# Performance work log

Hardware: AMD Instinct MI355X
Metric: run time of the kernel (lower is better)

The kernel has to match this reference:

```python
"""Hybrid decoder trunk with parallel head groups (Hymba-style integration).

Each of DEPTH layers:
  x = x + W_out( concat_groups[ mLSTM(h), MoBA(h), NSA(h) ] ),  h = RMSNorm(x)
  x = x + W2( relu(W1 RMSNorm(x))^2 )
One combined input projection per layer feeds all head groups; its columns are
partitioned among the groups. All mixers are causal.
Input  x: (BATCH, SEQ, D_MODEL) float32.
Output  : (BATCH, SEQ, D_MODEL).
"""
import math
import jax, jax.numpy as jnp
from jax import lax
import numpy as np

D_MODEL = 1024
BATCH = 4
SEQ = 8192
DEPTH = 2

D_MIX = D_MODEL
HEAD_DIM = 64
M_WIDTH = D_MIX // 2
M_HEAD_DIM = 128
M_HEADS = M_WIDTH // M_HEAD_DIM
M_CHUNK = 64
CONV_W = 4
B_WIDTH = D_MIX // 4
B_HEADS = B_WIDTH // HEAD_DIM
MOBA_BLOCK = 256
MOBA_TOPK = 3
N_WIDTH = D_MIX // 4
N_HEADS = N_WIDTH // HEAD_DIM
CMP_LEN = 32
CMP_STRIDE = 16
CMP_HIDDEN = 128
SEL_BLOCK = 64
SEL_TOPK = 16
WINDOW = 512
Q_BLOCK = 64
D_FF = 4 * D_MODEL
ROPE_THETA = 500000.0
ROT_DIM = HEAD_DIM // 4
NORM_EPS = 1e-6
NEG = -1e30
BIG = 1e9

SPLITS = ((M_WIDTH,) * 4 + (M_HEADS, M_HEADS)
          + (B_WIDTH,) * 3
          + (N_WIDTH,) + (HEAD_DIM,) * 6
          + (3 * N_HEADS,))
D_IN = sum(SPLITS)
SPLIT_POINTS = tuple(int(v) for v in np.cumsum(SPLITS)[:-1])


def rmsnorm(x, g):
    xf = x.astype(jnp.float32)
    y = xf * lax.rsqrt(jnp.mean(xf * xf, axis=-1, keepdims=True) + NORM_EPS)
    return (y * g.astype(jnp.float32)).astype(x.dtype)


def partial_rope(x):
    S = x.shape[-2]
    half = ROT_DIM // 2
    inv_freq = jnp.exp(-math.log(ROPE_THETA) * jnp.arange(half, dtype=jnp.float32) * (2.0 / ROT_DIM))
    ang = jnp.arange(S, dtype=jnp.float32)[:, None] * inv_freq[None, :]
    cos, sin = jnp.cos(ang), jnp.sin(ang)
    x1, x2, rest = x[..., :half], x[..., half:ROT_DIM], x[..., ROT_DIM:]
    return jnp.concatenate([x1 * cos - x2 * sin, x2 * cos + x1 * sin, rest], axis=-1)


def causal_conv(x, w):
    S = x.shape[1]
    xp = jnp.pad(x, ((0, 0), (CONV_W - 1, 0), (0, 0)))
    return sum(xp[:, j:j + S] * w[j] for j in range(CONV_W))


def masked_softmax(s, mask):
    p = jax.nn.softmax(jnp.where(mask, s, NEG), axis=-1)
    return jnp.where(mask, p, 0.0)


def mlstm(q, k, v, o_pre, i_pre, f_pre, norm_g):
    """q,k,v,o_pre [B,S,M_WIDTH]; i_pre,f_pre [B,S,M_HEADS]  -> [B,S,M_WIDTH]"""
    B, S, _ = q.shape
    NC, L, H, D = S // M_CHUNK, M_CHUNK, M_HEADS, M_HEAD_DIM

    def to_chunks(t):
        return t.reshape(B, NC, L, H, D).transpose(1, 0, 3, 2, 4)

    qc, kc, vc = to_chunks(q), to_chunks(k) * (D ** -0.5), to_chunks(v)
    lf = jax.nn.log_sigmoid(f_pre).reshape(B, NC, L, H).transpose(1, 0, 3, 2)
    li = i_pre.reshape(B, NC, L, H).transpose(1, 0, 3, 2)
    causal = jnp.tril(jnp.ones((L, L), dtype=bool))

    def step(carry, xs):
        C, n, m = carry
        qt, kt, vt, lft, lit = xs
        b = jnp.cumsum(lft, axis=-1)
        dmat = jnp.where(causal, b[..., :, None] - b[..., None, :] + lit[..., None, :], -jnp.inf)
        inter = b + m[..., None]
        m_t = jnp.maximum(inter, jnp.max(dmat, axis=-1))
        w_intra = jnp.exp(dmat - m_t[..., None])
        w_prev = jnp.exp(inter - m_t)
        s = jnp.einsum('bhtd,bhsd->bhts', qt, kt) * w_intra
        num = jnp.einsum('bhts,bhse->bhte', s, vt) + w_prev[..., None] * jnp.einsum('bhtd,bhde->bhte', qt, C)
        den = jnp.sum(s, axis=-1) + w_prev * jnp.einsum('bhtd,bhd->bht', qt, n)
        h = num / jnp.maximum(jnp.abs(den), jnp.exp(-m_t))[..., None]
        b_last = b[..., -1]
        g = b_last[..., None] - b + lit
        m_new = jnp.maximum(b_last + m, jnp.max(g, axis=-1))
        a = jnp.exp(b_last + m - m_new)
        w_s = jnp.exp(g - m_new[..., None])
        C = a[..., None, None] * C + jnp.einsum('bhs,bhsd,bhse->bhde', w_s, kt, vt)
        n = a[..., None] * n + jnp.einsum('bhs,bhsd->bhd', w_s, kt)
        return (C, n, m_new), h

    init = (jnp.zeros((B, H, D, D), jnp.float32), jnp.zeros((B, H, D), jnp.float32),
            jnp.zeros((B, H), jnp.float32))
    _, h = lax.scan(step, init, (qc, kc, vc, lf, li))
    h = h.transpose(1, 0, 3, 2, 4).reshape(B, S, H, D)
    h = rmsnorm(h, norm_g.reshape(H, D)).reshape(B, S, M_WIDTH)
    return jax.nn.sigmoid(o_pre) * h


def moba(q, k, v, q_g, k_g):
    """MoBA block-sparse attention. q,k,v [B,S,B_WIDTH] -> [B,S,B_WIDTH]"""
    B, S, _ = q.shape
    H, D, BS = B_HEADS, HEAD_DIM, MOBA_BLOCK
    heads = lambda t: t.reshape(B, S, H, D).transpose(0, 2, 1, 3)
    q = partial_rope(rmsnorm(heads(q), q_g))
    k = partial_rope(rmsnorm(heads(k), k_g))
    v = heads(v)
    NB = -(-S // BS)
    pad = NB * BS - S
    kp = jnp.pad(k, ((0, 0), (0, 0), (0, pad), (0, 0)))
    vp = jnp.pad(v, ((0, 0), (0, 0), (0, pad), (0, 0)))
    kb = kp.reshape(B, H, NB, BS, D)
    vb = vp.reshape(B, H, NB, BS, D)
    kmean = jnp.mean(kb, axis=3)
    topk = min(MOBA_TOPK, NB)
    scale = D ** -0.5
    gather = jax.vmap(jax.vmap(lambda blocks, idx: blocks[idx]))

    def block(j):
        t0 = j * Q_BLOCK
        tq = t0 + jnp.arange(Q_BLOCK)
        qj = lax.dynamic_slice_in_dim(q, t0, Q_BLOCK, axis=2)
        own = t0 // BS
        gs = jnp.einsum('bhqd,bhnd->bhqn', qj, kmean)
        gs = jnp.where(jnp.arange(NB) < own, gs, NEG)
        _, idx = lax.top_k(gs, topk)
        gk, gv = gather(kb, idx), gather(vb, idx)
        s_sel = jnp.einsum('bhqd,bhqrkd->bhqrk', qj, gk) * scale
        s_sel = jnp.where((jnp.arange(topk) < own)[:, None], s_sel, NEG).reshape(B, H, Q_BLOCK, topk * BS)
        ko = lax.dynamic_slice_in_dim(kp, own * BS, BS, axis=2)
        vo = lax.dynamic_slice_in_dim(vp, own * BS, BS, axis=2)
        s_own = jnp.einsum('bhqd,bhkd->bhqk', qj, ko) * scale
        s_own = jnp.where(own * BS + jnp.arange(BS)[None, :] <= tq[:, None], s_own, NEG)
        p = jax.nn.softmax(jnp.concatenate([s_sel, s_own], axis=-1), axis=-1)
        p_sel = p[..., :topk * BS].reshape(B, H, Q_BLOCK, topk, BS)
        p_own = p[..., topk * BS:]
        return (jnp.einsum('bhqrk,bhqrkd->bhqd', p_sel, gv)
                + jnp.einsum('bhqk,bhkd->bhqd', p_own, vo))

    out = lax.map(block, jnp.arange(S // Q_BLOCK))
    return out.transpose(1, 0, 3, 2, 4).reshape(B, S, B_WIDTH)


def nsa(q, kc, vc, ks, vs, kw, vw, g_pre, q_g, k_g, pe, w1, w2):
    """Native sparse attention. q [B,S,N_WIDTH]; k*/v* [B,S,HEAD_DIM]; g_pre [B,S,3*N_HEADS]"""
    B, S, _ = q.shape
    H, D = N_HEADS, HEAD_DIM
    scale = D ** -0.5
    q = rmsnorm(q.reshape(B, S, H, D), q_g).transpose(0, 2, 1, 3)
    qr = partial_rope(q)
    ks = partial_rope(rmsnorm(ks, k_g[1]))
    kw = partial_rope(rmsnorm(kw, k_g[2]))

    n_sub = CMP_LEN // CMP_STRIDE
    Nc = S // CMP_STRIDE - n_sub + 1

    def compress(t, pe_, w1_, w2_):
        c = t.reshape(B, S // CMP_STRIDE, CMP_STRIDE, D)
        blocks = jnp.concatenate([c[:, r:Nc + r] for r in range(n_sub)], axis=2) + pe_
        hid = jax.nn.silu(blocks.reshape(B, Nc, CMP_LEN * D) @ w1_)
        return hid @ w2_

    Kc = rmsnorm(compress(kc, pe[0], w1[0], w2[0]), k_g[0])
    Vc = compress(vc, pe[1], w1[1], w2[1])
    c_end = jnp.arange(Nc) * CMP_STRIDE + CMP_LEN - 1

    Nsel = S // SEL_BLOCK
    c_start = np.arange(Nc) * CMP_STRIDE
    s_start = np.arange(Nsel) * SEL_BLOCK
    overlap = jnp.asarray(((c_start[:, None] < s_start[None, :] + SEL_BLOCK)
                           & (c_start[:, None] + CMP_LEN > s_start[None, :])).astype(np.float32))
    ksb = ks.reshape(B, Nsel, SEL_BLOCK, D)
    vsb = vs.reshape(B, Nsel, SEL_BLOCK, D)
    ksel = min(SEL_TOPK, Nsel)
    gather_b = jax.vmap(lambda blocks, idx: blocks[idx])
    kw_pad = jnp.pad(kw, ((0, 0), (WINDOW, 0), (0, 0)))
    vw_pad = jnp.pad(vw, ((0, 0), (WINDOW, 0), (0, 0)))
    gates = jax.nn.sigmoid(g_pre).reshape(B, S, 3, H)

    def block(j):
        t0 = j * Q_BLOCK
        tq = t0 + jnp.arange(Q_BLOCK)
        qj = lax.dynamic_slice_in_dim(q, t0, Q_BLOCK, axis=2)
        qrj = lax.dynamic_slice_in_dim(qr, t0, Q_BLOCK, axis=2)
        s_c = jnp.einsum('bhqd,bcd->bhqc', qj, Kc) * scale
        p_c = masked_softmax(s_c, c_end[None, :] <= tq[:, None])
        o_c = jnp.einsum('bhqc,bcd->bhqd', p_c, Vc)
        imp = jnp.einsum('bhqc,cn->bqn', p_c, overlap)
        blk_q = tq // SEL_BLOCK
        jn = jnp.arange(Nsel)
        causal_blk = jn[None, :] <= blk_q[:, None]
        forced = causal_blk & ((jn[None, :] == 0) | (jn[None, :] >= blk_q[:, None] - 1))
        imp = jnp.where(forced, BIG, jnp.where(causal_blk, imp, NEG))
        _, sidx = lax.top_k(imp, ksel)
        gk, gv = gather_b(ksb, sidx), gather_b(vsb, sidx)
        pos = sidx[..., None] * SEL_BLOCK + jnp.arange(SEL_BLOCK)
        mask_s = (pos <= tq[None, :, None, None])[:, None]
        s_s = jnp.where(mask_s, jnp.einsum('bhqd,bqrkd->bhqrk', qrj, gk) * scale, NEG)
        p_s = jax.nn.softmax(s_s.reshape(B, H, Q_BLOCK, ksel * SEL_BLOCK), axis=-1)
        o_s = jnp.einsum('bhqrk,bqrkd->bhqd', p_s.reshape(B, H, Q_BLOCK, ksel, SEL_BLOCK), gv)
        kwj = lax.dynamic_slice_in_dim(kw_pad, t0, WINDOW + Q_BLOCK, axis=1)
        vwj = lax.dynamic_slice_in_dim(vw_pad, t0, WINDOW + Q_BLOCK, axis=1)
        posw = t0 - WINDOW + jnp.arange(WINDOW + Q_BLOCK)
        mask_w = ((posw[None, :] <= tq[:, None]) & (posw[None, :] > tq[:, None] - WINDOW)
                  & (posw[None, :] >= 0))
        s_w = jnp.where(mask_w, jnp.einsum('bhqd,bkd->bhqk', qrj, kwj) * scale, NEG)
        o_w = jnp.einsum('bhqk,bkd->bhqd', jax.nn.softmax(s_w, axis=-1), vwj)
        gj = lax.dynamic_slice_in_dim(gates, t0, Q_BLOCK, axis=1).transpose(0, 2, 3, 1)[..., None]
        return gj[:, 0] * o_c + gj[:, 1] * o_s + gj[:, 2] * o_w

    out = lax.map(block, jnp.arange(S // Q_BLOCK))
    return out.transpose(1, 0, 3, 2, 4).reshape(B, S, N_WIDTH)


def setup_inputs(seed: int = 0) -> dict:
    key = jax.random.key(seed)
    ks = jax.random.split(key, 20)
    nrm = lambda k, shape, s: jax.random.normal(k, shape, jnp.float32) * s
    L = DEPTH
    b_i = nrm(ks[2], (L, M_HEADS), 0.1)
    b_f = jnp.linspace(3.0, 6.0, M_HEADS, dtype=jnp.float32)[None, :] + nrm(ks[3], (L, M_HEADS), 0.1)
    return {
        "x": nrm(ks[0], (BATCH, SEQ, D_MODEL), 1.0),
        "w_in": nrm(ks[1], (L, D_MODEL, D_IN), D_MODEL ** -0.5),
        "b_if": jnp.concatenate([b_i, b_f], axis=-1),
        "conv_qk": nrm(ks[4], (L, CONV_W, 2 * M_WIDTH), CONV_W ** -0.5),
        "m_norm": 1.0 + nrm(ks[5], (L, M_WIDTH), 0.02),
        "moba_qk_norm": 1.0 + nrm(ks[6], (L, 2, HEAD_DIM), 0.02),
        "nsa_q_norm": 1.0 + nrm(ks[7], (L, HEAD_DIM), 0.02),
        "nsa_k_norm": 1.0 + nrm(ks[8], (L, 3, HEAD_DIM), 0.02),
        "cmp_pe": nrm(ks[9], (L, 2, CMP_LEN, HEAD_DIM), 0.02),
        "cmp_w1": nrm(ks[10], (L, 2, CMP_LEN * HEAD_DIM, CMP_HIDDEN), (CMP_LEN * HEAD_DIM) ** -0.5),
        "cmp_w2": nrm(ks[11], (L, 2, CMP_HIDDEN, HEAD_DIM), CMP_HIDDEN ** -0.5),
        "w_out": nrm(ks[12], (L, D_MIX, D_MODEL), D_MIX ** -0.5),
        "norm_mix": 1.0 + nrm(ks[13], (L, D_MODEL), 0.02),
        "norm_ffn": 1.0 + nrm(ks[14], (L, D_MODEL), 0.02),
        "w_ff1": nrm(ks[15], (L, D_MODEL, D_FF), D_MODEL ** -0.5),
        "w_ff2": nrm(ks[16], (L, D_FF, D_MODEL), D_FF ** -0.5),
    }


def reference(x, w_in, b_if, conv_qk, m_norm, moba_qk_norm, nsa_q_norm, nsa_k_norm,
              cmp_pe, cmp_w1, cmp_w2, w_out, norm_mix, norm_ffn, w_ff1, w_ff2):
    for l in range(DEPTH):
        h = rmsnorm(x, norm_mix[l])
        proj = jnp.einsum('bsd,de->bse', h, w_in[l]).astype(jnp.float32)
        (m_q, m_k, m_v, m_o, m_i, m_f, b_q, b_k, b_v,
         n_q, n_kc, n_vc, n_ks, n_vs, n_kw, n_vw, n_g) = jnp.split(proj, SPLIT_POINTS, axis=-1)
        qk = jax.nn.silu(causal_conv(jnp.concatenate([m_q, m_k], axis=-1), conv_qk[l]))
        gif = jnp.concatenate([m_i, m_f], axis=-1) + b_if[l]
        y_m = mlstm(qk[..., :M_WIDTH], qk[..., M_WIDTH:], m_v, m_o,
                    gif[..., :M_HEADS], gif[..., M_HEADS:], m_norm[l])
        y_b = moba(b_q, b_k, b_v, moba_qk_norm[l, 0], moba_qk_norm[l, 1])
        y_n = nsa(n_q, n_kc, n_vc, n_ks, n_vs, n_kw, n_vw, n_g, nsa_q_norm[l], nsa_k_norm[l],
                  cmp_pe[l], cmp_w1[l], cmp_w2[l])
        mix = jnp.concatenate([y_m, y_b, y_n], axis=-1).astype(x.dtype)
        x = x + jnp.einsum('bse,ed->bsd', mix, w_out[l])
        h = rmsnorm(x, norm_ffn[l])
        u = jnp.square(jax.nn.relu(jnp.einsum('bsd,df->bsf', h, w_ff1[l])))
        x = x + jnp.einsum('bsf,fd->bsd', u, w_ff2[l])
    return x
```

## Files before the change

kernel.hip:

```cpp
#include <hip/hip_runtime.h>
#include <hip/hip_cooperative_groups.h>
#include <cstdio>
#include <cstdint>
namespace cg = cooperative_groups;
namespace pg8 {
#define PG8_LAS __attribute__((address_space(3)))
typedef unsigned short bf16_t;
typedef short bf16x8 __attribute__((ext_vector_type(8)));
typedef float f32x4 __attribute__((ext_vector_type(4)));
typedef unsigned u32x4 __attribute__((ext_vector_type(4)));
constexpr int BM = 256, BK = 64, HALF = 128, HTB = HALF * BK * 2  , STAGE_BYTES = 8 * HTB, NXCD = 8, WGM = 8;

__host__ __device__ __forceinline__ int lds_byte(int r, int c) { const int st = (r >> 4) * 2 + (c >> 5), rr = r & 15, cc = c & 31, ob = rr * 64 + cc * 2; return st * 1024 + (ob ^ (((ob >> 9) & 1) << 5)); }
__host__ __device__ __forceinline__ void stage_rc(int b, int& R, int& C) { const int st = b / 1024, sb = b % 1024, swz = sb ^ (((sb >> 9) & 1) << 5); R = (st >> 1) * 16 + swz / 64; C = (st & 1) * 32 + (swz % 64) / 2; }
__host__ __device__ __forceinline__ int perm32(int rho) { const int n = rho >> 4, i = rho & 15; return 8 * (i >> 2) + 4 * n + (i & 3); }

struct Unit { int pm, pn; };
struct Gemm { const bf16_t* A; const bf16_t* Bt; int M, N, K; };

struct StaticOrder {
    int nM, nN, nwg, G, c;
    __host__ __device__ void init(int M, int N, int G_, int c_) { nM = M / BM; nN = N / BM; nwg = nM * nN; G = G_; c = c_; }
    __host__ __device__ bool next(int i, Unit& u) const {
        const long L = (long)i * G + c; if (L >= nwg) return false;
        int wgid = (int)L; { const int q = nwg / NXCD, r = nwg % NXCD, xcd = wgid % NXCD, off = wgid / NXCD; wgid = (xcd < r ? xcd * (q + 1) : r * (q + 1) + (xcd - r) * q) + off; }
        const int nig = WGM * nN, gid = wgid / nig, fm = gid * WGM, gsz = (nM - fm) < WGM ? (nM - fm) : WGM;
        u.pm = fm + ((wgid % nig) % gsz); u.pn = (wgid % nig) / gsz; return true;
    }
    __device__ __forceinline__ void a_ready(const Unit&) const {}
    __device__ __forceinline__ void done(const Unit&) const {}
};

__device__ __forceinline__ unsigned f2bf_u(float f) { unsigned u = __builtin_bit_cast(unsigned, f); return (u + 0x7fffu + ((u >> 16) & 1u)) >> 16; }
__device__ __forceinline__ unsigned pk2bf(float lo, float hi) { return f2bf_u(lo) | (f2bf_u(hi) << 16); }

__device__ __forceinline__ unsigned cvtpk_bf16(float lo, float hi) { typedef float f2_ __attribute__((ext_vector_type(2))); typedef __bf16 b2_ __attribute__((ext_vector_type(2)));
    f2_ v = {lo, hi}; b2_ b = __builtin_convertvector(v, b2_); return __builtin_bit_cast(unsigned, b); }
__device__ __forceinline__ float swz_xor16(float v) { return __uint_as_float((unsigned)__builtin_amdgcn_ds_swizzle((int)__float_as_uint(v), 0x1F | (16 << 10))); }
__device__ __forceinline__ float half_sum(float v) { auto rr = __builtin_amdgcn_permlane32_swap(__float_as_uint(v), __float_as_uint(v), false, false); return __uint_as_float(rr[0]) + __uint_as_float(rr[1]); }
__device__ __forceinline__ float row_rstd(const unsigned long long* ssq, int row) { return __builtin_amdgcn_rsqf((float)ssq[row] * (1.0f / (1048576.0f * 1024.0f)) + 1e-6f); }

struct EpiProj {
    static constexpr bool PERM = true, AFTER_DRAIN = false;
    bf16_t* O; int ldc; float* gates; int gate0; const unsigned long long* ssp;
    __device__ __forceinline__ void operator()(const f32x4 (&acc)[2][2][4][2], const Unit& u, int wr, int wc, int fr, int fq) const {
        const int row0 = u.pm * BM + wr * 64 + fr; const int col0 = u.pn * BM + wc * 32 + 8 * fq;
        float rsv[2][4];
#pragma unroll
        for (int ai = 0; ai < 2; ++ai)
#pragma unroll
            for (int m = 0; m < 4; ++m) rsv[ai][m] = row_rstd(ssp, row0 + ai * HALF + m * 16);
#pragma unroll
        for (int ai = 0; ai < 2; ++ai)
#pragma unroll
            for (int m = 0; m < 4; ++m) { const int row = row0 + ai * HALF + m * 16; bf16_t* rowp = O + (size_t)row * ldc + col0; const float rs = rsv[ai][m];
#pragma unroll
                for (int bj = 0; bj < 2; ++bj) { const f32x4 v0 = acc[ai][bj][m][0] * rs, v1 = acc[ai][bj][m][1] * rs;
                    u32x4 w; w.x = cvtpk_bf16(v0[0], v0[1]); w.y = cvtpk_bf16(v0[2], v0[3]); w.z = cvtpk_bf16(v1[0], v1[1]); w.w = cvtpk_bf16(v1[2], v1[3]);
                    *(u32x4*)(rowp + bj * HALF) = w;
                    const int c = col0 + bj * HALF - gate0;
                    if (c >= 0 && c < 32) { float* g = gates + (size_t)row * 32 + c; *(f32x4*)g = v0; *(f32x4*)(g + 4) = v1; } } }
    }
};
struct EpiRelu2 {
    static constexpr bool PERM = true, AFTER_DRAIN = false;
    bf16_t* O; int ldc; const unsigned long long* ssp;
    __device__ __forceinline__ void operator()(const f32x4 (&acc)[2][2][4][2], const Unit& u, int wr, int wc, int fr, int fq) const {
        const int row0 = u.pm * BM + wr * 64 + fr; const int col0 = u.pn * BM + wc * 32 + 8 * fq;
        float rsv[2][4];
#pragma unroll
        for (int ai = 0; ai < 2; ++ai)
#pragma unroll
            for (int m = 0; m < 4; ++m) rsv[ai][m] = row_rstd(ssp, row0 + ai * HALF + m * 16);
#pragma unroll
        for (int ai = 0; ai < 2; ++ai)
#pragma unroll
            for (int m = 0; m < 4; ++m) { const int row = row0 + ai * HALF + m * 16; bf16_t* rowp = O + (size_t)row * ldc + col0; const float rs = rsv[ai][m];
#pragma unroll
                for (int bj = 0; bj < 2; ++bj) { f32x4 v0 = acc[ai][bj][m][0] * rs, v1 = acc[ai][bj][m][1] * rs;
#pragma unroll
                    for (int e = 0; e < 4; ++e) { float a = v0[e] > 0.f ? v0[e] : 0.f; v0[e] = a * a; float b = v1[e] > 0.f ? v1[e] : 0.f; v1[e] = b * b; }
                    u32x4 w; w.x = cvtpk_bf16(v0[0], v0[1]); w.y = cvtpk_bf16(v0[2], v0[3]); w.z = cvtpk_bf16(v1[0], v1[1]); w.w = cvtpk_bf16(v1[2], v1[3]);
                    *(u32x4*)(rowp + bj * HALF) = w; } }
    }
};
struct EpiResid {
    static constexpr bool PERM = false, AFTER_DRAIN = false;
    const float* base; float* out; int ldc; bf16_t* xb; unsigned long long* ssp;
    __device__ __forceinline__ void operator()(const f32x4 (&acc)[2][2][4][2], const Unit& u, int wr, int wc, int fr, int fq) const {
        const int row0 = u.pm * BM + wr * 64 + fr; const int col0 = u.pn * BM + wc * 32 + 4 * fq;
#pragma unroll
        for (int ai = 0; ai < 2; ++ai)
#pragma unroll
            for (int m = 0; m < 4; ++m) { const int row = row0 + ai * HALF + m * 16; const size_t off = (size_t)row * ldc + col0; float ss = 0.f;
#pragma unroll
                for (int bj = 0; bj < 2; ++bj)
#pragma unroll
                    for (int n = 0; n < 2; ++n) { const size_t o = off + bj * HALF + n * 16; const f32x4 b = *(const f32x4*)(base + o); const f32x4 v = b + acc[ai][bj][m][n]; *(f32x4*)(out + o) = v;
                        if (xb) { ss += (v[0] * v[0] + v[1] * v[1]) + (v[2] * v[2] + v[3] * v[3]); typedef unsigned u32x2_ __attribute__((ext_vector_type(2)));
                            u32x2_ w; w.x = cvtpk_bf16(v[0], v[1]); w.y = cvtpk_bf16(v[2], v[3]); *(u32x2_*)(xb + o) = w; } }
                if (xb) { ss += swz_xor16(ss); ss = half_sum(ss); if (fq == 0) atomicAdd(ssp + row, (unsigned long long)(ss * 1048576.0f + 0.5f)); } }
    }
};

struct EpiAny {
    static constexpr bool AFTER_DRAIN = false;
    int kind; bool perm;
    bf16_t* O; int ldc; float* gates; int gate0; const float* base; float* out; bf16_t* xb; unsigned long long* ssp;
    __device__ __forceinline__ void operator()(const f32x4 (&acc)[2][2][4][2], const Unit& u, int wr, int wc, int fr, int fq) const {
        if (kind == 0) { EpiProj e{O, ldc, gates, gate0, ssp}; e(acc, u, wr, wc, fr, fq); }
        else if (kind == 1) { EpiRelu2 e{O, ldc, ssp}; e(acc, u, wr, wc, fr, fq); }
        else { EpiResid e{base, out, ldc, xb, ssp}; e(acc, u, wr, wc, fr, fq); }
    }
};
template <class Epi, class Sched, bool ALIGN_EPI = false, bool SP2 = false>
__device__ __forceinline__ void gemm_phase(PG8_LAS unsigned char* lds, const Gemm g, const Sched& S, const Epi& E, const int tid) {
    const int wid = __builtin_amdgcn_readfirstlane(tid >> 6), lane = tid & 63, wr = wid >> 2, wc = wid & 3, fr = lane & 15, fq = lane >> 4;
    const int K = g.K, nt = K / BK;
    unsigned voffA[2], voffB[2];
#pragma unroll
    for (int i = 0; i < 2; ++i) { int R, C; stage_rc(tid * 16 + i * 8192, R, C); const int Rb = E.perm ? ((R & ~31) + perm32(R & 31)) : R;
        voffA[i] = (unsigned)(R * K + C) * 2u; voffB[i] = (unsigned)(Rb * K + C) * 2u; }
    const size_t kstep = (size_t)(BK * 2);
    const size_t hstep = (size_t)HALF * K * 2;
    const size_t tstep = 2 * hstep;
    const unsigned ldsw = (unsigned)wid * 1024u;
    const int aoff = lds_byte(wr * 64 + fr, fq * 8), boff = lds_byte(wc * 32 + fr, fq * 8);
#define PG8_SA(b, h) (((b) * 2 + (h)) * HTB)
#define PG8_SB(b, h) ((4 + (b) * 2 + (h)) * HTB)
#define PG8_STAGE(bufoff, gbase, voff) do { _Pragma("unroll") for (int _i = 0; _i < 2; ++_i) \
        __builtin_amdgcn_global_load_lds((const unsigned*)((const char*)(gbase) + (voff)[_i]), (PG8_LAS unsigned*)(lds + (bufoff) + ldsw + _i * 8192), 16, 0, 0); } while (0)
#define PG8_LDA(dst, b, h) do { _Pragma("unroll") for (int m = 0; m < 4; ++m) _Pragma("unroll") for (int k = 0; k < 2; ++k) dst[m][k] = *(const PG8_LAS bf16x8*)(lds + PG8_SA(b, h) + aoff + m * 2048 + k * 1024); } while (0)
#define PG8_LDB(dst, b, h) do { _Pragma("unroll") for (int n = 0; n < 2; ++n) _Pragma("unroll") for (int k = 0; k < 2; ++k) dst[n][k] = *(const PG8_LAS bf16x8*)(lds + PG8_SB(b, h) + boff + n * 2048 + k * 1024); } while (0)
#define PG8_MMA(ai, bj, At, Bt) do { __builtin_amdgcn_s_setprio(1); _Pragma("unroll") for (int m = 0; m < 4; ++m) _Pragma("unroll") for (int n = 0; n < 2; ++n) _Pragma("unroll") for (int k = 0; k < 2; ++k) \
        acc[ai][bj][m][n] = __builtin_amdgcn_mfma_f32_16x16x32_bf16(Bt[n][k], At[m][k], acc[ai][bj][m][n], 0, 0, 0); __builtin_amdgcn_s_setprio(0); } while (0)
#define PG8_WAIT_V(n) asm volatile("s_waitcnt vmcnt(" #n ")" ::: "memory")
#define PG8_WAIT_L(n) asm volatile("s_waitcnt lgkmcnt(" #n ")" ::: "memory")
#define PG8_BAR __builtin_amdgcn_s_barrier()
#define PG8_SCHED __builtin_amdgcn_sched_barrier(0)
    Unit cur, nxt; int ui = 0;
    if (!S.next(0, cur)) return;
    f32x4 acc[2][2][4][2];
#pragma unroll
    for (int a = 0; a < 2; ++a)
#pragma unroll
        for (int b = 0; b < 2; ++b)
#pragma unroll
            for (int m = 0; m < 4; ++m)
#pragma unroll
                for (int n = 0; n < 2; ++n) acc[a][b][m][n] = (f32x4){0.f, 0.f, 0.f, 0.f};
    bf16x8 At[4][2], B0[2][2], B1[2][2];
    const char* cA = (const char*)g.A + (size_t)cur.pm * tstep; const char* cB = (const char*)g.Bt + (size_t)cur.pn * tstep;
    S.a_ready(cur);
    if constexpr (SP2) {
        PG8_STAGE(PG8_SB(0, 0), cB, voffB); PG8_STAGE(PG8_SB(0, 1), cB + hstep, voffB); PG8_STAGE(PG8_SA(0, 0), cA, voffA); PG8_STAGE(PG8_SA(0, 1), cA + hstep, voffA);
        if (wr == 1) PG8_BAR;
        PG8_WAIT_V(2); PG8_BAR;
        PG8_STAGE(PG8_SB(1, 0), cB + kstep, voffB); PG8_STAGE(PG8_SA(1, 0), cA + kstep, voffA); PG8_STAGE(PG8_SB(1, 1), cB + hstep + kstep, voffB);
        PG8_WAIT_V(6); PG8_BAR;
    } else {
        PG8_STAGE(PG8_SB(0, 0), cB, voffB); PG8_STAGE(PG8_SA(0, 0), cA, voffA); PG8_STAGE(PG8_SB(0, 1), cB + hstep, voffB); PG8_STAGE(PG8_SA(0, 1), cA + hstep, voffA);
        if (wr == 1) PG8_BAR;
        PG8_WAIT_V(4); PG8_BAR;
        PG8_STAGE(PG8_SB(1, 0), cB + kstep, voffB); PG8_STAGE(PG8_SA(1, 0), cA + kstep, voffA); PG8_STAGE(PG8_SB(1, 1), cB + hstep + kstep, voffB);
        PG8_WAIT_V(6); PG8_BAR;
    }
    for (;;) {
        const bool has_next = S.next(ui + 1, nxt);
        const char* nA = has_next ? (const char*)g.A + (size_t)nxt.pm * tstep : cA; const char* nB = has_next ? (const char*)g.Bt + (size_t)nxt.pn * tstep : cB;
        for (int t = 0; t < nt; t += 2) {
            const bool last = (t == nt - 2);
            const char* a1 = cA + (size_t)(t + 1) * kstep;
            const char* a2 = last ? nA : cA + (size_t)(t + 2) * kstep; const char* b2 = last ? nB : cB + (size_t)(t + 2) * kstep;
            const char* a3 = a2 + kstep; const char* b3 = b2 + kstep;
            if (last && has_next) S.a_ready(nxt);
            if constexpr (SP2) {
            PG8_LDB(B0, 0, 0); PG8_LDB(B1, 0, 1); PG8_SCHED; PG8_LDA(At, 0, 0); PG8_STAGE(PG8_SA(1, 1), a1 + hstep, voffA);
            PG8_WAIT_V(8); PG8_WAIT_L(0); PG8_BAR; PG8_MMA(0, 0, At, B0); PG8_MMA(0, 1, At, B1); PG8_BAR; PG8_SCHED;
            PG8_LDA(At, 0, 1); PG8_STAGE(PG8_SB(0, 0), b2, voffB); PG8_STAGE(PG8_SB(0, 1), b2 + hstep, voffB); PG8_STAGE(PG8_SA(0, 0), a2, voffA);
            PG8_WAIT_V(8); PG8_WAIT_L(0); PG8_BAR; PG8_MMA(1, 0, At, B0); PG8_MMA(1, 1, At, B1); PG8_BAR; PG8_SCHED;
            PG8_LDB(B0, 1, 0); PG8_LDB(B1, 1, 1); PG8_SCHED; PG8_LDA(At, 1, 0); PG8_STAGE(PG8_SA(0, 1), a2 + hstep, voffA);
            PG8_WAIT_V(8); PG8_WAIT_L(0); PG8_BAR; PG8_MMA(0, 0, At, B0); PG8_MMA(0, 1, At, B1); PG8_BAR; PG8_SCHED;
            PG8_LDA(At, 1, 1); PG8_STAGE(PG8_SB(1, 0), b3, voffB); PG8_STAGE(PG8_SB(1, 1), b3 + hstep, voffB); PG8_STAGE(PG8_SA(1, 0), a3, voffA);
            PG8_WAIT_V(8); PG8_WAIT_L(0); PG8_BAR; PG8_MMA(1, 0, At, B0); PG8_MMA(1, 1, At, B1); PG8_BAR; PG8_SCHED;
            } else {
            PG8_LDB(B0, 0, 0); PG8_SCHED; PG8_LDA(At, 0, 0); PG8_STAGE(PG8_SA(1, 1), a1 + hstep, voffA);
            PG8_WAIT_L(8); PG8_BAR; PG8_WAIT_L(0); PG8_MMA(0, 0, At, B0); PG8_BAR; PG8_SCHED;
            PG8_LDB(B1, 0, 1); PG8_STAGE(PG8_SB(0, 0), b2, voffB);
            PG8_BAR; PG8_WAIT_L(0); PG8_MMA(0, 1, At, B1); PG8_BAR;
            PG8_LDA(At, 0, 1); PG8_STAGE(PG8_SA(0, 0), a2, voffA);
            PG8_BAR; PG8_WAIT_L(0); PG8_MMA(1, 0, At, B0); PG8_BAR; PG8_SCHED;
            PG8_STAGE(PG8_SB(0, 1), b2 + hstep, voffB);
            PG8_WAIT_V(6); PG8_BAR; PG8_MMA(1, 1, At, B1); PG8_BAR;
            PG8_LDB(B0, 1, 0); PG8_SCHED; PG8_LDA(At, 1, 0); PG8_STAGE(PG8_SA(0, 1), a2 + hstep, voffA);
            PG8_WAIT_L(8); PG8_BAR; PG8_WAIT_L(0); PG8_MMA(0, 0, At, B0); PG8_BAR; PG8_SCHED;
            PG8_LDB(B1, 1, 1); PG8_STAGE(PG8_SB(1, 0), b3, voffB);
            PG8_BAR; PG8_WAIT_L(0); PG8_MMA(0, 1, At, B1); PG8_BAR;
            PG8_LDA(At, 1, 1); PG8_STAGE(PG8_SA(1, 0), a3, voffA);
            PG8_BAR; PG8_WAIT_L(0); PG8_MMA(1, 0, At, B0); PG8_BAR; PG8_SCHED;
            PG8_STAGE(PG8_SB(1, 1), b3 + hstep, voffB);
            PG8_WAIT_V(6); PG8_BAR; PG8_MMA(1, 1, At, B1); PG8_BAR;
            }
        }
        if constexpr (ALIGN_EPI) { if (wr == 0) PG8_BAR; }
        if constexpr (!Epi::AFTER_DRAIN) { E(acc, cur, wr, wc, fr, fq); S.done(cur); }
        if (!has_next) break;
#pragma unroll
        for (int a = 0; a < 2; ++a)
#pragma unroll
            for (int b = 0; b < 2; ++b)
#pragma unroll
                for (int m = 0; m < 4; ++m)
#pragma unroll
                    for (int n = 0; n < 2; ++n) acc[a][b][m][n] = (f32x4){0.f, 0.f, 0.f, 0.f};
        cur = nxt; cA = nA; cB = nB; ++ui;
        if constexpr (ALIGN_EPI) { if (wr == 1) PG8_BAR; }
    }
    PG8_WAIT_V(0);
    if constexpr (!ALIGN_EPI) { if (wr == 0) PG8_BAR; }
    PG8_BAR;
    if constexpr (Epi::AFTER_DRAIN) { E.fused(acc, cur, wr, wc, fr, fq, lds, wid, lane); S.done(cur); }
#undef PG8_SA
#undef PG8_SB
#undef PG8_STAGE
#undef PG8_LDA
#undef PG8_LDB
#undef PG8_MMA
#undef PG8_WAIT_V
#undef PG8_WAIT_L
#undef PG8_BAR
#undef PG8_SCHED
}
}

typedef unsigned short bf16;
constexpr int NB = 4, SEQ = 8192, T = NB * SEQ, DM = 1024, DFF = 4096, DEPTH = 2;
constexpr int DIN = 3476, DINP = 3584;
constexpr int C_MQ = 0, C_MK = 512, C_MV = 1024, C_MO = 1536, C_BQ = 2048, C_BK = 2304, C_BV = 2560, C_NQ = 2816,
              C_NKC = 3072, C_NVC = 3136, C_NKS = 3200, C_NVS = 3264, C_NKW = 3328, C_NVW = 3392, C_GATE = 3456;
constexpr int NCMP = 511;
constexpr float EPS = 1e-6f;

__device__ __forceinline__ float bf2f(bf16 v) { return __builtin_bit_cast(float, (unsigned)v << 16); }
__device__ __forceinline__ bf16 f2bf(float f) { return (bf16)pg8::f2bf_u(f); }
template <int MASK> __device__ __forceinline__ float shx(float v) {
    if constexpr (MASK == 32) { auto rr = __builtin_amdgcn_permlane32_swap(__float_as_uint(v), __float_as_uint(v), false, false);
        return __uint_as_float(__builtin_amdgcn_mbcnt_lo(~0u, 0u) == 32u ? rr[0] : rr[1]); }
    else return __uint_as_float((unsigned)__builtin_amdgcn_ds_swizzle((int)__float_as_uint(v), 0x1F | (MASK << 10)));
}
template <int MASK> __device__ __forceinline__ unsigned shxu(unsigned v) { return __float_as_uint(shx<MASK>(__uint_as_float(v))); }
__device__ __forceinline__ float wave_sum(float v) {
    v += shx<1>(v); v += shx<2>(v); v += shx<4>(v); v += shx<8>(v); v += shx<16>(v);
    auto rr = __builtin_amdgcn_permlane32_swap(__float_as_uint(v), __float_as_uint(v), false, false); return __uint_as_float(rr[0]) + __uint_as_float(rr[1]);
}
__device__ __forceinline__ float wave_max(float v) {
    v = fmaxf(v, shx<1>(v)); v = fmaxf(v, shx<2>(v)); v = fmaxf(v, shx<4>(v)); v = fmaxf(v, shx<8>(v)); v = fmaxf(v, shx<16>(v));
    auto rr = __builtin_amdgcn_permlane32_swap(__float_as_uint(v), __float_as_uint(v), false, false); return fmaxf(__uint_as_float(rr[0]), __uint_as_float(rr[1]));
}
__device__ __forceinline__ float zf_() { float z = 0.f; asm volatile("" : "+v"(z)); return z; }
__device__ __forceinline__ float rcpf_(float x) { return __builtin_amdgcn_rcpf(x); }
__device__ __forceinline__ float sigmoidf_(float x) { return rcpf_(1.f + __expf(-x)); }
__device__ __forceinline__ float log_sigmoidf_(float x) { return fminf(x, 0.f) - __logf(1.f + __expf(-fabsf(x))); }
__device__ __forceinline__ void rope_cs(int pos, int f, float& c, float& s) {
    const float invf = f == 0 ? 1.0f : f == 1 ? 0.193922758102417f : f == 2 ? 0.03760603442788124f : f == 3 ? 0.007292666472494602f : f == 4 ? 0.0014142136787995696f
                     : f == 5 ? 0.00027424818836152554f : f == 6 ? 5.318298644851893e-05f : 1.031338433676865e-05f;
    const float ang = (float)pos * invf;
    const float k = rintf(ang * 0.15915493667125702f);
    float r = fmaf(-k, 6.2831854820251465f, ang); r = fmaf(-k, -1.7484555314695172e-07f, r);
    c = __cosf(r); s = __sinf(r);
}


__device__ __forceinline__ float dot64(const bf16* __restrict__ kp, const float* q) {
    const uint4* k4 = (const uint4*)kp; float a = 0.f;
#pragma unroll
    for (int j = 0; j < 8; ++j) { const uint4 w = k4[j]; const unsigned ww[4] = {w.x, w.y, w.z, w.w};
#pragma unroll
        for (int e = 0; e < 4; ++e) { a = fmaf(q[8 * j + 2 * e], __builtin_bit_cast(float, ww[e] << 16), a); a = fmaf(q[8 * j + 2 * e + 1], __builtin_bit_cast(float, ww[e] & 0xffff0000u), a); } }
    return a;
}
__device__ __forceinline__ void dot64x4(const bf16* __restrict__ kp, const float (*q)[64], float (&a)[4]) {
    const uint4* k4 = (const uint4*)kp; a[0] = a[1] = a[2] = a[3] = 0.f;
#pragma unroll
    for (int j = 0; j < 8; ++j) { const uint4 w = k4[j]; const unsigned ww[4] = {w.x, w.y, w.z, w.w};
#pragma unroll
        for (int e = 0; e < 4; ++e) { const float k0 = __builtin_bit_cast(float, ww[e] << 16), k1 = __builtin_bit_cast(float, ww[e] & 0xffff0000u);
#pragma unroll
            for (int h = 0; h < 4; ++h) { a[h] = fmaf(q[h][8 * j + 2 * e], k0, a[h]); a[h] = fmaf(q[h][8 * j + 2 * e + 1], k1, a[h]); } } }
}

__host__ __device__ __forceinline__ int win_src(int n) {
    if (n < 2048) return n;
    if (n < 3456) return n + 8;
    if (n < 3464) return n - 3456 + 2048;
    if (n < 3476) return n;
    return -1;
}


__device__ __forceinline__ void ph_convert_w(const float* __restrict__ W, int K, int N, int NP, bf16* __restrict__ WT, int mode, int item, bool act, int t, float* tile  , const float* __restrict__ gk = nullptr) {
    const int nbx = NP / 64; const int n0 = (item % nbx) * 64, k0 = (item / nbx) * 64, c = t & 63, r = t >> 6;
    if (act) { const int src = mode ? win_src(n0 + c) : (n0 + c);
#pragma unroll
        for (int i = 0; i < 16; ++i) { const int k = r + 4 * i; tile[k * 65 + c] = (src >= 0) ? W[(size_t)(k0 + k) * N + src] * (gk ? gk[k0 + k] : 1.f) : 0.f; } }
    __syncthreads();
    if (act) {
#pragma unroll 4
        for (int i = 0; i < 16; ++i) { const int n = r + 4 * i; WT[(size_t)(n0 + n) * K + k0 + c] = f2bf(tile[c * 65 + n]); } }
    __syncthreads();
}
__device__ __forceinline__ void ph_rmsnorm_row(const float* __restrict__ x, const float* __restrict__ g, bf16* __restrict__ H, int row, int lane) {
    const float4* xr = (const float4*)(x + (size_t)row * DM) + lane;
    float4 v[4]; float s = 0.f;
#pragma unroll
    for (int j = 0; j < 4; ++j) { v[j] = xr[64 * j]; s += v[j].x * v[j].x + v[j].y * v[j].y + v[j].z * v[j].z + v[j].w * v[j].w; }
    const float rstd = rsqrtf(wave_sum(s) * (1.f / DM) + EPS);
    uint2* o = (uint2*)(H + (size_t)row * DM) + lane;
#pragma unroll
    for (int j = 0; j < 4; ++j) { const float4 gg = ((const float4*)g)[lane + 64 * j];
        uint2 w; w.x = pg8::pk2bf(v[j].x * rstd * gg.x, v[j].y * rstd * gg.y); w.y = pg8::pk2bf(v[j].z * rstd * gg.z, v[j].w * rstd * gg.w); o[64 * j] = w; }
}
typedef unsigned u32x4p __attribute__((ext_vector_type(4)));
__device__ __forceinline__ void ph_x_row(const float* __restrict__ x, bf16* __restrict__ XB, unsigned long long* __restrict__ ssq, int row, int lane) {
    const float4* xr = (const float4*)(x + (size_t)row * DM) + lane;
    float4 v[4]; float s = 0.f;
#pragma unroll
    for (int j = 0; j < 4; ++j) { v[j] = xr[64 * j]; s += v[j].x * v[j].x + v[j].y * v[j].y + v[j].z * v[j].z + v[j].w * v[j].w; }
    s = wave_sum(s);
    uint2* o = (uint2*)(XB + (size_t)row * DM) + lane;
#pragma unroll
    for (int j = 0; j < 4; ++j) { uint2 w; w.x = pg8::cvtpk_bf16(v[j].x, v[j].y); w.y = pg8::cvtpk_bf16(v[j].z, v[j].w); o[64 * j] = w; }
    if (lane == 0) ssq[row] = (unsigned long long)(s * 1048576.0f + 0.5f);
}
__device__ __forceinline__ void ph_prep(bf16* __restrict__ P, const float* __restrict__ tab, const float* __restrict__ moba_g, const float* __restrict__ nsa_qg, const float* __restrict__ nsa_kg,
                                        float* __restrict__ kmean, int item, bool act, int t, float* red  ) {
    const int lane = t & 63, wid = t >> 6, tb = item % 128, kind = item / 128, rg = lane >> 3, dch = lane & 7;
    if (act) {
        int col; const float* g; bool rope;
        if (kind < 4) { col = C_BQ + kind * 64; g = moba_g; rope = true; }
        else if (kind < 8) { col = C_BK + (kind - 4) * 64; g = moba_g + 64; rope = true; }
        else if (kind < 12) { col = C_NQ + (kind - 8) * 64; g = nsa_qg; rope = false; }
        else if (kind == 12) { col = C_NKS; g = nsa_kg + 64; rope = true; }
        else { col = C_NKW; g = nsa_kg + 128; rope = true; }
        float gd[8];
#pragma unroll
        for (int e = 0; e < 8; ++e) gd[e] = g[dch * 8 + e];
        const int row0 = tb * 256 + wid * 64 + rg;
        u32x4p raw[8];
#pragma unroll
        for (int it = 0; it < 8; ++it) raw[it] = *(const u32x4p*)(P + (size_t)(row0 + it * 8) * DINP + col + dch * 8);
        float ks[8];
#pragma unroll
        for (int e = 0; e < 8; ++e) ks[e] = 0.f;
#pragma unroll
        for (int it = 0; it < 8; ++it) {
            const int row = row0 + it * 8, pos = row & (SEQ - 1);
            float y[8]; float ss = 0.f;
#pragma unroll
            for (int e = 0; e < 4; ++e) { y[2 * e] = __builtin_bit_cast(float, raw[it][e] << 16); y[2 * e + 1] = __builtin_bit_cast(float, raw[it][e] & 0xffff0000u); ss += y[2 * e] * y[2 * e] + y[2 * e + 1] * y[2 * e + 1]; }
            ss += shx<1>(ss); ss += shx<2>(ss); ss += shx<4>(ss);
            const float rstd = rsqrtf(ss * (1.f / 64.f) + EPS);
#pragma unroll
            for (int e = 0; e < 8; ++e) y[e] *= rstd * gd[e];
            if (rope) {
                float o[8];
#pragma unroll
                for (int e = 0; e < 8; ++e) o[e] = shx<1>(y[e]);
                if (dch < 2) { const float4 c0 = *(const float4*)(tab + pos * 16), c1 = *(const float4*)(tab + pos * 16 + 4), s0 = *(const float4*)(tab + pos * 16 + 8), s1 = *(const float4*)(tab + pos * 16 + 12);
                    const float cs[8] = {c0.x, c0.y, c0.z, c0.w, c1.x, c1.y, c1.z, c1.w}, sn[8] = {s0.x, s0.y, s0.z, s0.w, s1.x, s1.y, s1.z, s1.w};
#pragma unroll
                    for (int e = 0; e < 8; ++e) y[e] = dch ? (y[e] * cs[e] + o[e] * sn[e]) : (y[e] * cs[e] - o[e] * sn[e]); }
            }
            u32x4p w; w[0] = pg8::pk2bf(y[0], y[1]); w[1] = pg8::pk2bf(y[2], y[3]); w[2] = pg8::pk2bf(y[4], y[5]); w[3] = pg8::pk2bf(y[6], y[7]);
            *(u32x4p*)(P + (size_t)row * DINP + col + dch * 8) = w;
#pragma unroll
            for (int e = 0; e < 8; ++e) ks[e] += y[e];
        }
        if (kind >= 4 && kind < 8) {
#pragma unroll
            for (int e = 0; e < 8; ++e) { ks[e] += shx<8>(ks[e]); ks[e] += shx<16>(ks[e]); ks[e] += shx<32>(ks[e]); }
            if (rg == 0) {
#pragma unroll
                for (int e = 0; e < 8; ++e) red[wid * 64 + dch * 8 + e] = ks[e]; }
        }
    }
    __syncthreads();
    if (act && kind >= 4 && kind < 8 && wid == 0) { const float s = red[lane] + red[64 + lane] + red[128 + lane] + red[192 + lane];
        const int b = tb >> 5, n = tb & 31; kmean[(((size_t)b * 4 + (kind - 4)) * 32 + n) * 64 + lane] = s * (1.f / 256.f); }
    __syncthreads();
}
__device__ __forceinline__ void ph_compress(const bf16* __restrict__ P, const float* __restrict__ pe, const float* __restrict__ w1, const float* __restrict__ w2, const float* __restrict__ kg0,
                                            float* __restrict__ KVc, bf16* __restrict__ KVcb, int item, bool act, int t, float* sm  ) {
    float* in = sm; float* hid = sm + 2048;
    const int i = item % NCMP, b = (item / NCMP) & 3, kv = item / (NCMP * 4);
    const int col = kv ? C_NVC : C_NKC;
    if (act) for (int e = t; e < 2048; e += 256) { const int p = e >> 6, d = e & 63; in[e] = bf2f(P[(size_t)(b * SEQ + 16 * i + p) * DINP + col + d]) + pe[(kv * 32 + p) * 64 + d]; }
    __syncthreads();
    if (act && t < 128) { const float* w = w1 + (size_t)kv * 2048 * 128 + t; float a = 0.f;
#pragma unroll 8
        for (int k = 0; k < 2048; ++k) a = fmaf(in[k], w[(size_t)k * 128], a);
        hid[t] = a * rcpf_(1.f + __expf(-a)); }
    __syncthreads();
    if (act && t < 64) { const float* ww = w2 + (size_t)kv * 128 * 64 + t; float o = 0.f;
#pragma unroll 8
        for (int j = 0; j < 128; ++j) o = fmaf(hid[j], ww[j * 64], o);
        if (kv == 0) { const float ss = wave_sum(o * o); o = o * rsqrtf(ss * (1.f / 64.f) + EPS) * kg0[t]; }
        KVc[(((size_t)kv * NB + b) * 512 + i) * 64 + t] = o; KVcb[(((size_t)kv * NB + b) * 512 + i) * 64 + t] = f2bf(o);
        if (i == NCMP - 1) KVcb[(((size_t)kv * NB + b) * 512 + NCMP) * 64 + t] = 0; }
    __syncthreads();
}
__device__ __forceinline__ float conv_silu(const bf16* __restrict__ P, const float* __restrict__ cw  , int rowbase, int t, int c) {
    float a = 0.f;
#pragma unroll
    for (int j = 0; j < 4; ++j) { const int tt = t - 3 + j; if (tt >= 0) a = fmaf(cw[j * 1024 + c], bf2f(P[(size_t)(rowbase + tt) * DINP + c]), a); }
    return a * rcpf_(1.f + __expf(-a));
}
__device__ __forceinline__ void ph_mlstm_local(const bf16* __restrict__ P, const float* __restrict__ G, const float* __restrict__ cw, const float* __restrict__ bif,
                                               float* __restrict__ Cst, float* __restrict__ nst, float* __restrict__ dec, int u, bool act, int tid, unsigned char* sm) {
    bf16 (*ks)[128] = (bf16 (*)[128])sm; bf16 (*vs)[128] = (bf16 (*)[128])(sm + 16384); float* wS = (float*)(sm + 32768); float* lf = wS + 64;
    const int c = u & 127, h = (u >> 7) & 3, b = u >> 9;
    const int rowbase = b * SEQ, t0 = c * 64;
    if (act) {
        for (int e = tid; e < 64 * 128; e += 256) { const int s = e >> 7, d = e & 127;
            ks[s][d] = f2bf(conv_silu(P, cw, rowbase, t0 + s, 512 + h * 128 + d) * 0.08838834764831845f);
            vs[s][d] = P[(size_t)(rowbase + t0 + s) * DINP + C_MV + h * 128 + d]; }
        if (tid < 64) lf[tid] = log_sigmoidf_(G[(size_t)(rowbase + t0 + tid) * 32 + 4 + h] + bif[4 + h]);
    }
    __syncthreads();
    if (act && tid == 0) { float acc = 0.f;
        for (int s = 0; s < 64; ++s) { acc += lf[s]; lf[s] = acc; }
        dec[u] = __expf(acc); }
    __syncthreads();
    if (act && tid < 64) wS[tid] = __expf(lf[63] - lf[tid] + G[(size_t)(rowbase + t0 + tid) * 32 + h] + bif[h]);
    __syncthreads();
    if (act) {
        const int d = tid >> 1, e0 = (tid & 1) * 64;
        float acc[64];
#pragma unroll
        for (int e = 0; e < 64; ++e) acc[e] = 0.f;
        float an = 0.f;
        for (int s = 0; s < 64; ++s) { const float kw = wS[s] * bf2f(ks[s][d]); an += kw;
#pragma unroll
            for (int e = 0; e < 64; ++e) acc[e] = fmaf(kw, bf2f(vs[s][e0 + e]), acc[e]); }
        float* o = Cst + ((size_t)u * 128 + d) * 128 + e0;
#pragma unroll
        for (int e = 0; e < 64; ++e) o[e] = acc[e];
        if ((tid & 1) == 0) nst[(size_t)u * 128 + d] = an;
    }
    __syncthreads();
}
__device__ __forceinline__ void ph_mlstm_scan(float* __restrict__ Cst, float* __restrict__ nst, const float* __restrict__ dec, int item, int tid) {
    const int bh = item / 65, part = item % 65;
    float* base; int stride;
    if (part < 64) { base = Cst + (size_t)bh * 128 * 16384 + part * 256 + tid; stride = 16384; }
    else { if (tid >= 128) return; base = nst + (size_t)bh * 128 * 128 + tid; stride = 128; }
    float C = 0.f;
    for (int c = 0; c < 128; ++c) { const float dC = base[(size_t)c * stride]; base[(size_t)c * stride] = C; C = dec[bh * 128 + c] * C + dC; }
}
__device__ __forceinline__ void ph_mlstm_out(const bf16* __restrict__ P, const float* __restrict__ G, const float* __restrict__ cw, const float* __restrict__ bif,
                                             const float* __restrict__ Cst, const float* __restrict__ nst, const float* __restrict__ mnorm, bf16* __restrict__ MIX, int u, bool act, int tid, unsigned char* sm) {
    bf16 (*qs)[128] = (bf16 (*)[128])sm; float* ksS = (float*)(sm + 16384); bf16 (*ks)[128] = (bf16 (*)[128])ksS; bf16 (*vs)[128] = (bf16 (*)[128])(sm + 32768);
    float* bb = (float*)(sm + 49152); float* li = bb + 64;
    const int c = u & 127, h = (u >> 7) & 3, b = u >> 9;
    const int rowbase = b * SEQ, t0 = c * 64;
    if (act) {
        for (int e = tid; e < 64 * 128; e += 256) { const int s = e >> 7, d = e & 127;
            qs[s][d] = f2bf(conv_silu(P, cw, rowbase, t0 + s, h * 128 + d));
            ks[s][d] = f2bf(conv_silu(P, cw, rowbase, t0 + s, 512 + h * 128 + d) * 0.08838834764831845f);
            vs[s][d] = P[(size_t)(rowbase + t0 + s) * DINP + C_MV + h * 128 + d]; }
        if (tid < 64) { bb[tid] = log_sigmoidf_(G[(size_t)(rowbase + t0 + tid) * 32 + 4 + h] + bif[4 + h]); li[tid] = G[(size_t)(rowbase + t0 + tid) * 32 + h] + bif[h]; }
    }
    __syncthreads();
    if (act && tid == 0) { float acc = 0.f; for (int s = 0; s < 64; ++s) { acc += bb[s]; bb[s] = acc; } }
    __syncthreads();
    const int t = tid >> 2, part = tid & 3;
    float sreg[16];
    if (act) {
        const int s0 = part * 16;
#pragma unroll
        for (int j = 0; j < 16; ++j) { const int s = s0 + j; float a = 0.f;
            if (s <= t) { for (int d = 0; d < 128; ++d) a = fmaf(bf2f(qs[t][d]), bf2f(ks[s][d]), a); a *= __expf(bb[t] - bb[s] + li[s]); }
            sreg[j] = a; }
    }
    __syncthreads();
    float* S = ksS;
    if (act) {
#pragma unroll
        for (int j = 0; j < 16; ++j) S[t * 64 + part * 16 + j] = sreg[j];
    }
    __syncthreads();
    if (act) {
        const float Ft = __expf(bb[t]);
        float den = 0.f;
        for (int s = 0; s <= t; ++s) den += S[t * 64 + s];
        { const float* np = nst + (size_t)u * 128; float a = 0.f; for (int d = 0; d < 128; ++d) a = fmaf(bf2f(qs[t][d]), np[d], a); den += Ft * a; }
        const int e0 = part * 32;
        float acc[32];
#pragma unroll
        for (int e = 0; e < 32; ++e) acc[e] = 0.f;
        { const float* Cp = Cst + (size_t)u * 16384 + e0;
          for (int d = 0; d < 128; ++d) { const float qd = bf2f(qs[t][d]);
#pragma unroll
              for (int e = 0; e < 32; ++e) acc[e] = fmaf(qd, Cp[d * 128 + e], acc[e]); } }
#pragma unroll
        for (int e = 0; e < 32; ++e) acc[e] *= Ft;
        for (int s = 0; s <= t; ++s) { const float w = S[t * 64 + s];
#pragma unroll
            for (int e = 0; e < 32; ++e) acc[e] = fmaf(w, bf2f(vs[s][e0 + e]), acc[e]); }
        const float inv = rcpf_(fmaxf(fabsf(den), 1.f));
        float ss = 0.f;
#pragma unroll
        for (int e = 0; e < 32; ++e) { acc[e] *= inv; ss += acc[e] * acc[e]; }
        ss += shx<1>(ss); ss += shx<2>(ss);
        const float rstd = rsqrtf(ss * (1.f / 128.f) + EPS);
        const size_t row = (size_t)(rowbase + t0 + t);
#pragma unroll
        for (int e = 0; e < 32; ++e) { const int cc = h * 128 + e0 + e;
            const float o = sigmoidf_(bf2f(P[row * DINP + C_MO + cc]));
            MIX[row * DM + cc] = f2bf(acc[e] * rstd * mnorm[cc] * o); }
    }
    __syncthreads();
}

__device__ __forceinline__ void ph_moba(const bf16* __restrict__ P, const float* __restrict__ kmean, bf16* __restrict__ MIX, int gw, int lane, float* q) {
    const int bh = gw >> 13, tq = gw & (SEQ - 1), b = bh >> 2, h = bh & 3, own = tq >> 8;
    const size_t row = (size_t)b * SEQ + tq;
    __builtin_amdgcn_s_waitcnt(0); __builtin_amdgcn_wave_barrier();
    q[lane] = bf2f(P[row * DINP + C_BQ + h * 64 + lane]);
    __builtin_amdgcn_s_waitcnt(0); __builtin_amdgcn_wave_barrier();
    float gs = -3.0e38f;
    if (lane < 32) { if (lane < own) { const float* km = kmean + (((size_t)b * 4 + h) * 32 + lane) * 64; float a = 0.f; for (int d = 0; d < 64; ++d) a = fmaf(q[d], km[d], a); gs = a; } else gs = -1e30f; }
    int blk[4]; bool val[4];
#pragma unroll
    for (int r = 0; r < 3; ++r) { const float m = wave_max(gs); const unsigned long long bal = __ballot(gs == m); const int idx = __ffsll((long long)bal) - 1;
        blk[r] = idx; val[r] = (r < own); if (lane == idx) gs = -3.0e38f; }
    blk[3] = own; val[3] = true;
    float s[4][4]; float mx = -1e30f;
#pragma unroll
    for (int g = 0; g < 4; ++g)
#pragma unroll
        for (int i = 0; i < 4; ++i) { float a = -1e30f;
            if (val[g]) { const int pos = blk[g] * 256 + i * 64 + lane;
                if (g < 3 || pos <= tq) { const bf16* kp = P + ((size_t)b * SEQ + pos) * DINP + C_BK + h * 64; a = dot64(kp, q) * 0.125f; } }
            s[g][i] = a; mx = fmaxf(mx, a); }
    mx = wave_max(mx);
    float l = 0.f;
#pragma unroll
    for (int g = 0; g < 4; ++g)
#pragma unroll
        for (int i = 0; i < 4; ++i) { const float p = (s[g][i] > -1e29f) ? __expf(s[g][i] - mx) : 0.f; s[g][i] = p; l += p; }
    l = wave_sum(l);
    float o = 0.f;
#pragma unroll
    for (int g = 0; g < 4; ++g) { if (!val[g]) continue;
#pragma unroll
        for (int i = 0; i < 4; ++i) { const bf16* vp = P + ((size_t)b * SEQ + blk[g] * 256 + i * 64) * DINP + C_BV + h * 64 + lane;
            for (int src = 0; src < 64; ++src) { const float p = __shfl(s[g][i], src); o = fmaf(p, bf2f(vp[(size_t)src * DINP]), o); } } }
    MIX[row * DM + 512 + h * 64 + lane] = f2bf(o * rcpf_(l));
}

__device__ __forceinline__ void ph_nsa(const bf16* __restrict__ P, const float* __restrict__ G, const float* __restrict__ tab, const float* __restrict__ KVc, bf16* __restrict__ MIX, int gw, int lane, float* sm) {
    float (*qn)[64] = (float (*)[64])sm; float (*qr)[64] = (float (*)[64])(sm + 256); float* ps = sm + 512;
    const int b = gw >> 13, tq = gw & (SEQ - 1), blkq = tq >> 6;
    const size_t row = (size_t)b * SEQ + tq;
    __builtin_amdgcn_s_waitcnt(0); __builtin_amdgcn_wave_barrier();
#pragma unroll
    for (int h = 0; h < 4; ++h) { const float x = bf2f(P[row * DINP + C_NQ + h * 64 + lane]); qn[h][lane] = x;
        float y = x; const float other = shx<8>(x);
        if (lane < 16) { const int f = lane & 7; const float c = tab[tq * 16 + f], s = tab[tq * 16 + 8 + f]; y = (lane < 8) ? (x * c - other * s) : (x * c + other * s); }
        qr[h][lane] = y; }
    __builtin_amdgcn_s_waitcnt(0); __builtin_amdgcn_wave_barrier();
    const float* Kc = KVc + (size_t)b * 512 * 64; const float* Vc = KVc + ((size_t)NB + b) * 512 * 64;
    float out[4] = {0.f, 0.f, 0.f, 0.f};
    float gate[3][4];
#pragma unroll
    for (int br = 0; br < 3; ++br)
#pragma unroll
        for (int h = 0; h < 4; ++h) gate[br][h] = sigmoidf_(G[row * 32 + 8 + br * 4 + h]);
    const int ncv = (tq >= 31) ? ((tq - 31) >> 4) + 1 : 0;
    {
        float sc[8][4]; float mx[4] = {-1e30f, -1e30f, -1e30f, -1e30f};
#pragma unroll
        for (int i = 0; i < 8; ++i) { const int c = i * 64 + lane;
            float a[4] = {-1e30f, -1e30f, -1e30f, -1e30f};
            if (c < ncv) { const float* kp = Kc + (size_t)c * 64; a[0] = a[1] = a[2] = a[3] = 0.f;
                for (int d = 0; d < 64; ++d) { const float kd = kp[d]; a[0] = fmaf(qn[0][d], kd, a[0]); a[1] = fmaf(qn[1][d], kd, a[1]); a[2] = fmaf(qn[2][d], kd, a[2]); a[3] = fmaf(qn[3][d], kd, a[3]); }
#pragma unroll
                for (int h = 0; h < 4; ++h) a[h] *= 0.125f; }
#pragma unroll
            for (int h = 0; h < 4; ++h) { sc[i][h] = a[h]; mx[h] = fmaxf(mx[h], a[h]); } }
        float l[4];
#pragma unroll
        for (int h = 0; h < 4; ++h) { mx[h] = wave_max(mx[h]); l[h] = 0.f; }
#pragma unroll
        for (int i = 0; i < 8; ++i) { const int c = i * 64 + lane;
#pragma unroll
            for (int h = 0; h < 4; ++h) { const float p = (c < ncv) ? __expf(sc[i][h] - mx[h]) : 0.f; sc[i][h] = p; l[h] += p; } }
#pragma unroll
        for (int h = 0; h < 4; ++h) { l[h] = wave_sum(l[h]); l[h] = (l[h] > 0.f) ? rcpf_(l[h]) : 0.f; }
#pragma unroll
        for (int i = 0; i < 8; ++i) { float su = 0.f;
#pragma unroll
            for (int h = 0; h < 4; ++h) { sc[i][h] *= l[h]; su += sc[i][h]; }
            ps[i * 64 + lane] = su; }
        if (lane < 4) ps[512 + lane] = 0.f;
        float oc[4] = {0.f, 0.f, 0.f, 0.f};
#pragma unroll
        for (int i = 0; i < 8; ++i) { if (i * 64 >= ncv) break; const int nn = min(64, ncv - i * 64);
            for (int src = 0; src < nn; ++src) { const float v = Vc[(size_t)(i * 64 + src) * 64 + lane];
                oc[0] = fmaf(__shfl(sc[i][0], src), v, oc[0]); oc[1] = fmaf(__shfl(sc[i][1], src), v, oc[1]);
                oc[2] = fmaf(__shfl(sc[i][2], src), v, oc[2]); oc[3] = fmaf(__shfl(sc[i][3], src), v, oc[3]); } }
#pragma unroll
        for (int h = 0; h < 4; ++h) out[h] = gate[0][h] * oc[h];
    }
    __builtin_amdgcn_s_waitcnt(0); __builtin_amdgcn_wave_barrier();
    int sidx[16];
    {
        float v0, v1;
        { const int n = lane; float im = 0.f;
#pragma unroll
          for (int j = -1; j < 4; ++j) { const int c = 4 * n + j; if (c >= 0 && c < NCMP) im += ps[c]; }
          const bool causal = n <= blkq, forced = causal && (n == 0 || n >= blkq - 1);
          v0 = forced ? 1e9f : (causal ? im : -1e30f); }
        { const int n = lane + 64; float im = 0.f;
#pragma unroll
          for (int j = -1; j < 4; ++j) { const int c = 4 * n + j; if (c >= 0 && c < NCMP) im += ps[c]; }
          const bool causal = n <= blkq, forced = causal && (n == 0 || n >= blkq - 1);
          v1 = forced ? 1e9f : (causal ? im : -1e30f); }
#pragma unroll
        for (int k = 0; k < 16; ++k) { const float m = wave_max(fmaxf(v0, v1));
            const unsigned long long b0 = __ballot(v0 == m); int idx;
            if (b0) { idx = __ffsll((long long)b0) - 1; if (lane == idx) v0 = -3.0e38f; }
            else { const unsigned long long b1 = __ballot(v1 == m); idx = __ffsll((long long)b1) - 1; if (lane == idx) v1 = -3.0e38f; idx += 64; }
            sidx[k] = idx; }
    }
    {
        float sc[16][4]; float mx[4] = {-1e30f, -1e30f, -1e30f, -1e30f};
#pragma unroll
        for (int k = 0; k < 16; ++k) { const int n = sidx[k], pos = n * 64 + lane;
            float a[4] = {-1e30f, -1e30f, -1e30f, -1e30f};
            if (n <= blkq && pos <= tq) { const bf16* kp = P + ((size_t)b * SEQ + pos) * DINP + C_NKS; dot64x4(kp, qr, a);
#pragma unroll
                for (int h = 0; h < 4; ++h) a[h] *= 0.125f; }
#pragma unroll
            for (int h = 0; h < 4; ++h) { sc[k][h] = a[h]; mx[h] = fmaxf(mx[h], a[h]); } }
        float l[4];
#pragma unroll
        for (int h = 0; h < 4; ++h) { mx[h] = wave_max(mx[h]); l[h] = 0.f; }
#pragma unroll
        for (int k = 0; k < 16; ++k)
#pragma unroll
            for (int h = 0; h < 4; ++h) { const float p = (sc[k][h] > -1e29f) ? __expf(sc[k][h] - mx[h]) : 0.f; sc[k][h] = p; l[h] += p; }
#pragma unroll
        for (int h = 0; h < 4; ++h) l[h] = rcpf_(wave_sum(l[h]));
        float os[4] = {0.f, 0.f, 0.f, 0.f};
#pragma unroll
        for (int k = 0; k < 16; ++k) { const int n = sidx[k]; if (n > blkq) continue;
            const bf16* vp = P + ((size_t)b * SEQ + n * 64) * DINP + C_NVS + lane;
            for (int src = 0; src < 64; ++src) { const float v = bf2f(vp[(size_t)src * DINP]);
                os[0] = fmaf(__shfl(sc[k][0], src), v, os[0]); os[1] = fmaf(__shfl(sc[k][1], src), v, os[1]);
                os[2] = fmaf(__shfl(sc[k][2], src), v, os[2]); os[3] = fmaf(__shfl(sc[k][3], src), v, os[3]); } }
#pragma unroll
        for (int h = 0; h < 4; ++h) out[h] += gate[1][h] * os[h] * l[h];
    }
    {
        float sc[8][4]; float mx[4] = {-1e30f, -1e30f, -1e30f, -1e30f};
#pragma unroll
        for (int i = 0; i < 8; ++i) { const int pos = tq - 511 + i * 64 + lane;
            float a[4] = {-1e30f, -1e30f, -1e30f, -1e30f};
            if (pos >= 0) { const bf16* kp = P + ((size_t)b * SEQ + pos) * DINP + C_NKW; dot64x4(kp, qr, a);
#pragma unroll
                for (int h = 0; h < 4; ++h) a[h] *= 0.125f; }
#pragma unroll
            for (int h = 0; h < 4; ++h) { sc[i][h] = a[h]; mx[h] = fmaxf(mx[h], a[h]); } }
        float l[4];
#pragma unroll
        for (int h = 0; h < 4; ++h) { mx[h] = wave_max(mx[h]); l[h] = 0.f; }
#pragma unroll
        for (int i = 0; i < 8; ++i)
#pragma unroll
            for (int h = 0; h < 4; ++h) { const float p = (sc[i][h] > -1e29f) ? __expf(sc[i][h] - mx[h]) : 0.f; sc[i][h] = p; l[h] += p; }
#pragma unroll
        for (int h = 0; h < 4; ++h) l[h] = rcpf_(wave_sum(l[h]));
        float ow[4] = {0.f, 0.f, 0.f, 0.f};
#pragma unroll
        for (int i = 0; i < 8; ++i) { const int p0 = tq - 511 + i * 64; if (p0 + 63 < 0) continue;
            const int s0 = p0 < 0 ? -p0 : 0;
            for (int src = s0; src < 64; ++src) { const float v = bf2f(P[((size_t)b * SEQ + p0 + src) * DINP + C_NVW + lane]);
                ow[0] = fmaf(__shfl(sc[i][0], src), v, ow[0]); ow[1] = fmaf(__shfl(sc[i][1], src), v, ow[1]);
                ow[2] = fmaf(__shfl(sc[i][2], src), v, ow[2]); ow[3] = fmaf(__shfl(sc[i][3], src), v, ow[3]); } }
#pragma unroll
        for (int h = 0; h < 4; ++h) out[h] += gate[2][h] * ow[h] * l[h];
    }
#pragma unroll
    for (int h = 0; h < 4; ++h) MIX[row * DM + 768 + h * 64 + lane] = f2bf(out[h]);
}


#define LAS __attribute__((address_space(3)))
typedef short bf16x8 __attribute__((ext_vector_type(8)));
typedef float f32x16 __attribute__((ext_vector_type(16)));
typedef short s16x4 __attribute__((ext_vector_type(4)));
typedef unsigned u32x4v __attribute__((ext_vector_type(4)));
typedef float f32x2_t __attribute__((ext_vector_type(2)));
typedef __bf16 bf16x2_t __attribute__((ext_vector_type(2)));
constexpr int KROW = 144, VROW = 192;
constexpr int KBUF = 64 * KROW, VBUF = 64 * VROW, STG = KBUF + VBUF;
constexpr float SCL2 = 0.125f * 1.4426950408889634f;
constexpr float NEGBIG = -1e30f;

__device__ __forceinline__ unsigned cvtpk(float lo, float hi) { f32x2_t v = {lo, hi}; bf16x2_t b = __builtin_convertvector(v, bf16x2_t); return __builtin_bit_cast(unsigned, b); }
__device__ __forceinline__ int crow(int r, int hi) { return (r & 3) + 8 * (r >> 2) + 4 * hi; }
__device__ __forceinline__ s16x4 lds_tr(LAS const unsigned char* p) { return __builtin_bit_cast(s16x4, __builtin_amdgcn_ds_read_tr16_b64_v4i16((LAS s16x4*)p)); }

__device__ __forceinline__ bf16x8 scale_frag(bf16x8 v, float s) {
    const u32x4v w = __builtin_bit_cast(u32x4v, v); u32x4v o;
#pragma unroll
    for (int e = 0; e < 4; ++e) o[e] = cvtpk(__builtin_bit_cast(float, w[e] << 16) * s, __builtin_bit_cast(float, w[e] & 0xffff0000u) * s);
    return __builtin_bit_cast(bf16x8, o);
}
struct TileSrc { const bf16* k; const bf16* v; int stride; };
__device__ __forceinline__ void tile_load(u32x4v& kr, u32x4v& vr, const TileSrc& s, int t) {
    const int key = t >> 3, ch = t & 7;
    kr = *(const u32x4v*)(s.k + (size_t)key * s.stride + ch * 8); vr = *(const u32x4v*)(s.v + (size_t)key * s.stride + ch * 8);
}
__device__ __forceinline__ void tile_store(LAS unsigned char* buf, const u32x4v& kr, const u32x4v& vr, int t) {
    const int key = t >> 3, ch = t & 7;
    *(LAS u32x4v*)(buf + key * KROW + ch * 16) = kr; *(LAS u32x4v*)(buf + KBUF + key * VROW + ch * 16) = vr;
}
__device__ __forceinline__ void qk_tile(f32x16& p0, f32x16& p1, LAS const unsigned char* kb, const bf16x8 (&qf)[4], int r32, int hi, float cinit) {
    float ci = cinit; asm volatile("" : "+v"(ci));
#pragma unroll
    for (int r = 0; r < 16; ++r) { p0[r] = ci; p1[r] = ci; }
    LAS const unsigned char* a = kb + r32 * KROW + hi * 16;
#pragma unroll
    for (int ks = 0; ks < 4; ++ks) {
        const bf16x8 a0 = *(LAS const bf16x8*)(a + ks * 32), a1 = *(LAS const bf16x8*)(a + 32 * KROW + ks * 32);
        p0 = __builtin_amdgcn_mfma_f32_32x32x16_bf16(a0, qf[ks], p0, 0, 0, 0);
        p1 = __builtin_amdgcn_mfma_f32_32x32x16_bf16(a1, qf[ks], p1, 0, 0, 0);
    }
}
__device__ __forceinline__ void pv_tile(f32x16& o0, f32x16& o1, LAS const unsigned char* vb, const f32x16& p0, const f32x16& p1, int lane) {
    const int g = lane >> 4, i = lane & 15, hi = lane >> 5;
    LAS const unsigned char* base = vb + (4 * hi + (i >> 2)) * VROW + (16 * (g & 1) + 4 * (i & 3)) * 2;
#pragma unroll
    for (int s = 0; s < 4; ++s) {
        unsigned w[4];
#pragma unroll
        for (int e = 0; e < 4; ++e) { const int r = 8 * (s & 1) + 2 * e; w[e] = (s < 2) ? cvtpk(p0[r], p0[r + 1]) : cvtpk(p1[r], p1[r + 1]); }
        const u32x4v wv = {w[0], w[1], w[2], w[3]};
        const bf16x8 pf = __builtin_bit_cast(bf16x8, wv);
#pragma unroll
        for (int mb = 0; mb < 2; ++mb) {
            const s16x4 lo = lds_tr(base + s * 16 * VROW + mb * 64), hi4 = lds_tr(base + s * 16 * VROW + 8 * VROW + mb * 64);
            const bf16x8 vt = {lo[0], lo[1], lo[2], lo[3], hi4[0], hi4[1], hi4[2], hi4[3]};
            if (mb == 0) o0 = __builtin_amdgcn_mfma_f32_32x32x16_bf16(vt, pf, o0, 0, 0, 0);
            else o1 = __builtin_amdgcn_mfma_f32_32x32x16_bf16(vt, pf, o1, 0, 0, 0);
        }
    }
}
constexpr float SM_THR = 8.0f;
__device__ __forceinline__ void softmax_tile(f32x16& p0, f32x16& p1, f32x16& o0, f32x16& o1, float& mref, float& l, bool first) {
    float a = __builtin_fmaxf(__builtin_fmaxf(p0[0], p0[1]), p1[0]), b = __builtin_fmaxf(__builtin_fmaxf(p0[2], p0[3]), p1[1]);
    a = __builtin_fmaxf(__builtin_fmaxf(a, p1[2]), p1[3]);
#pragma unroll
    for (int r = 4; r < 16; r += 4) { a = __builtin_fmaxf(__builtin_fmaxf(a, p0[r]), p0[r + 1]); b = __builtin_fmaxf(__builtin_fmaxf(b, p0[r + 2]), p0[r + 3]);
        a = __builtin_fmaxf(__builtin_fmaxf(a, p1[r]), p1[r + 1]); b = __builtin_fmaxf(__builtin_fmaxf(b, p1[r + 2]), p1[r + 3]); }
    float rm = __builtin_fmaxf(a, b);
    { auto rr = __builtin_amdgcn_permlane32_swap(__float_as_uint(rm), __float_as_uint(rm), false, false); rm = __builtin_fmaxf(__uint_as_float(rr[0]), __uint_as_float(rr[1])); }
    if (first || __any(rm > SM_THR)) {
        const float dl = first ? rm : __builtin_fmaxf(rm, 0.f);
        mref += dl;
        const float f = __builtin_amdgcn_exp2f(-dl);
        l *= f;
#pragma unroll
        for (int r = 0; r < 16; ++r) { p0[r] -= dl; p1[r] -= dl; o0[r] *= f; o1[r] *= f; }
    }
    float s0 = 0.f, s1 = 0.f;
#pragma unroll
    for (int r = 0; r < 16; ++r) { p0[r] = __builtin_amdgcn_exp2f(p0[r]); p1[r] = __builtin_amdgcn_exp2f(p1[r]); s0 += p0[r]; s1 += p1[r]; }
    l += s0 + s1;
}

constexpr int MOBA_KM_OFF = 2 * STG, MOBA_TL_OFF = MOBA_KM_OFF + 32 * 64 * 4, MOBA_UW_OFF = MOBA_TL_OFF + 132 * 4;
__device__ __forceinline__ void moba_unit(const bf16* __restrict__ P, const float* __restrict__ kmean, bf16* __restrict__ MIX, int b, int h, int qb, int tid, LAS unsigned char* lds) {
    const int lane = tid & 63, wid = __builtin_amdgcn_readfirstlane(tid >> 6), r32 = lane & 31, hi = lane >> 5;
    LAS float* km = (LAS float*)(lds + MOBA_KM_OFF); LAS int* tl = (LAS int*)(lds + MOBA_TL_OFF); LAS unsigned* uw = (LAS unsigned*)(lds + MOBA_UW_OFF);
    const int own = qb, tq = qb * 256 + wid * 32 + r32;
    const size_t rowq = (size_t)b * SEQ + tq;
    const bf16* Pb = P + (size_t)b * SEQ * DINP;
    u32x4v kr, vr;
    { TileSrc s{Pb + (size_t)(own * 256) * DINP + C_BK + h * 64, Pb + (size_t)(own * 256) * DINP + C_BV + h * 64, DINP}; tile_load(kr, vr, s, tid); }
    bf16x8 qf[4];
#pragma unroll
    for (int ks = 0; ks < 4; ++ks) qf[ks] = *(const bf16x8*)(P + rowq * DINP + C_BQ + h * 64 + ks * 16 + hi * 8);
    for (int e = tid; e < own * 64; e += 512) km[e] = kmean[(((size_t)b * 4 + h) * 32) * 64 + e];
    __syncthreads();
    unsigned mask = 0u;
    {
        float qv[32];
#pragma unroll
        for (int ks = 0; ks < 4; ++ks)
#pragma unroll
            for (int j = 0; j < 8; ++j) qv[ks * 8 + j] = bf2f((bf16)qf[ks][j]);
        float b0 = -3e38f, b1 = -3e38f, b2 = -3e38f; int i0 = -1, i1 = -1, i2 = -1;
        for (int n = 0; n < own; ++n) {
            LAS const float* kp = km + n * 64 + hi * 8; float a = 0.f;
#pragma unroll
            for (int ks = 0; ks < 4; ++ks)
#pragma unroll
                for (int j = 0; j < 8; ++j) a = fmaf(qv[ks * 8 + j], kp[ks * 16 + j], a);
            a += shx<32>(a);
            if (a > b0) { b2 = b1; i2 = i1; b1 = b0; i1 = i0; b0 = a; i0 = n; }
            else if (a > b1) { b2 = b1; i2 = i1; b1 = a; i1 = n; }
            else if (a > b2) { b2 = a; i2 = n; }
        }
        if (i0 >= 0) mask |= 1u << i0; if (i1 >= 0) mask |= 1u << i1; if (i2 >= 0) mask |= 1u << i2;
    }
    { unsigned um = mask;
      um |= shxu<1>(um); um |= shxu<2>(um); um |= shxu<4>(um); um |= shxu<8>(um); um |= shxu<16>(um); um |= shxu<32>(um);
      if (lane == 0) uw[wid] = um; }
    tile_store(lds, kr, vr, tid);
    __syncthreads();
    if (tid == 0) { unsigned um = 0u; for (int w = 0; w < 8; ++w) um |= uw[w];
        int cnt = 0; for (int s = 0; s < 4; ++s) tl[cnt++] = own * 4 + s;
        for (int n = 0; n < own; ++n) if ((um >> n) & 1u) for (int s = 0; s < 4; ++s) tl[cnt++] = n * 4 + s;
        tl[131] = cnt; }
    __syncthreads();
    const int nt = tl[131];
#pragma unroll
    for (int ks = 0; ks < 4; ++ks) qf[ks] = scale_frag(qf[ks], SCL2);
    f32x16 o0, o1;
#pragma unroll
    for (int r = 0; r < 16; ++r) { o0[r] = zf_(); o1[r] = o0[r]; }
    float mref = 0.f, l = 0.f;
    for (int i = 0; i < nt; ++i) {
        const int tile = tl[i];
        if (i + 1 < nt) { const int nx = tl[i + 1]; TileSrc s{Pb + (size_t)(nx * 64) * DINP + C_BK + h * 64, Pb + (size_t)(nx * 64) * DINP + C_BV + h * 64, DINP}; tile_load(kr, vr, s, tid); }
        LAS const unsigned char* buf = lds + (i & 1) * STG;
        const int blk = tile >> 2, kbase = tile * 64;
        const bool sel = (blk == own) || ((mask >> blk) & 1u);
        if (__any(sel)) {
            f32x16 p0, p1;
            qk_tile(p0, p1, buf, qf, r32, hi, sel ? -mref : NEGBIG);
            if (blk == own) {
#pragma unroll
                for (int r = 0; r < 16; ++r) { const int k0 = kbase + crow(r, hi); p0[r] = (k0 <= tq) ? p0[r] : NEGBIG; p1[r] = (k0 + 32 <= tq) ? p1[r] : NEGBIG; }
            }
            softmax_tile(p0, p1, o0, o1, mref, l, i == 0);
            pv_tile(o0, o1, buf + KBUF, p0, p1, lane);
        }
        if (i + 1 < nt) tile_store(lds + ((i + 1) & 1) * STG, kr, vr, tid);
        __syncthreads();
    }
    l += shx<32>(l);
    const float inv = rcpf_(l);
    bf16* op = MIX + rowq * DM + 512 + h * 64 + 4 * hi;
#pragma unroll
    for (int g = 0; g < 4; ++g) {
        uint2 w0, w1;
        w0.x = cvtpk(o0[4 * g] * inv, o0[4 * g + 1] * inv); w0.y = cvtpk(o0[4 * g + 2] * inv, o0[4 * g + 3] * inv);
        w1.x = cvtpk(o1[4 * g] * inv, o1[4 * g + 1] * inv); w1.y = cvtpk(o1[4 * g + 2] * inv, o1[4 * g + 3] * inv);
        *(uint2*)(op + 8 * g) = w0; *(uint2*)(op + 32 + 8 * g) = w1;
    }
}

constexpr int NSA_S4_OFF = 2 * STG, NSA_L4_OFF = NSA_S4_OFF + 8 * 8 * 128 * 4, NSA_SM_OFF = NSA_L4_OFF + 8 * 8 * 128 * 4;
struct NsaCtx { const bf16* Pb; const bf16* Kcb; const bf16* Vcb; int b, jq, tid, lane, wid, r32, hi, tq; unsigned mk0, mk1, mk2, mk3; };

template <int MODE>
__device__ __forceinline__ void nsa_tiles(const NsaCtx& c, LAS unsigned char* lds, const bf16x8 (&qf)[4], int nt, f32x16& o0, f32x16& o1, float& m, float& l, float pre) {
    const int tid = c.tid, lane = c.lane, r32 = c.r32, hi = c.hi, tq = c.tq, jq = c.jq;
    const int nw = (jq < 8 ? jq : 8) + 1;
    auto tile_of = [&](int i) -> int { return MODE < 2 ? i : (i == 0 ? jq : (MODE == 2 ? i - 1 : jq - nw + i)); };
    auto src_of = [&](int t) -> TileSrc {
        if (MODE < 2) return TileSrc{c.Kcb + (size_t)t * 64 * 64, c.Vcb + (size_t)t * 64 * 64, 64};
        if (MODE == 2) return TileSrc{c.Pb + (size_t)t * 64 * DINP + C_NKS, c.Pb + (size_t)t * 64 * DINP + C_NVS, DINP};
        return TileSrc{c.Pb + (size_t)t * 64 * DINP + C_NKW, c.Pb + (size_t)t * 64 * DINP + C_NVW, DINP};
    };
    u32x4v kr, vr;
    { const TileSrc s = src_of(tile_of(0)); tile_load(kr, vr, s, tid); }
    tile_store(lds, kr, vr, tid);
    __syncthreads();
    const int ncv = (tq >= 31) ? ((tq - 31) >> 4) + 1 : 0;
    for (int i = 0; i < nt; ++i) {
        const int tile = tile_of(i);
        if (i + 1 < nt) { const TileSrc s = src_of(tile_of(i + 1)); tile_load(kr, vr, s, tid); }
        LAS const unsigned char* buf = lds + (i & 1) * STG;
        const int kbase = tile * 64;
        bool rowsel = true;
        if (MODE == 2 && tile != jq) { const unsigned w = (tile >> 5) == 0 ? c.mk0 : (tile >> 5) == 1 ? c.mk1 : (tile >> 5) == 2 ? c.mk2 : c.mk3; rowsel = (w >> (tile & 31)) & 1u; }
        if (MODE != 2 || __any(rowsel)) {
            f32x16 p0, p1;
            qk_tile(p0, p1, buf, qf, r32, hi, MODE < 2 ? 0.f : (rowsel ? -m : NEGBIG));
            if (MODE < 2) {
#pragma unroll
                for (int r = 0; r < 16; ++r) { const int k0 = kbase + crow(r, hi); p0[r] = (k0 < ncv) ? p0[r] : NEGBIG; p1[r] = (k0 + 32 < ncv) ? p1[r] : NEGBIG; }
            } else if (MODE == 2) {
                if (tile == jq) {
#pragma unroll
                    for (int r = 0; r < 16; ++r) { const int k0 = kbase + crow(r, hi); p0[r] = (k0 <= tq) ? p0[r] : NEGBIG; p1[r] = (k0 + 32 <= tq) ? p1[r] : NEGBIG; }
                }
            } else if (tile == jq || tile + 8 == jq) {
#pragma unroll
                for (int r = 0; r < 16; ++r) { const int k0 = kbase + crow(r, hi);
                    p0[r] = (k0 <= tq && k0 + 511 >= tq) ? p0[r] : NEGBIG; p1[r] = (k0 + 32 <= tq && k0 + 32 + 511 >= tq) ? p1[r] : NEGBIG; }
            }
            if (MODE == 0) {
                float tm = fmaxf(p0[0], p1[0]);
#pragma unroll
                for (int r = 1; r < 16; ++r) tm = fmaxf(tm, fmaxf(p0[r], p1[r]));
                tm = fmaxf(tm, shx<32>(tm));
                const float mn = fmaxf(m, tm); float s = 0.f;
#pragma unroll
                for (int r = 0; r < 16; ++r) { s += (p0[r] > -1e29f ? __builtin_amdgcn_exp2f(p0[r] - mn) : 0.f) + (p1[r] > -1e29f ? __builtin_amdgcn_exp2f(p1[r] - mn) : 0.f); }
                l = l * __builtin_amdgcn_exp2f(m - mn) + s; m = mn;
            } else if (MODE == 1) {
#pragma unroll
                for (int r = 0; r < 16; ++r) { p0[r] = (p0[r] > -1e29f) ? __builtin_amdgcn_exp2f(p0[r] - m) * pre : 0.f; p1[r] = (p1[r] > -1e29f) ? __builtin_amdgcn_exp2f(p1[r] - m) * pre : 0.f; }
                pv_tile(o0, o1, buf + KBUF, p0, p1, lane);
                LAS float* S4 = (LAS float*)(lds + NSA_S4_OFF) + (c.wid * 8 + (r32 & 7)) * 128; LAS float* L4 = (LAS float*)(lds + NSA_L4_OFF) + (c.wid * 8 + (r32 & 7)) * 128;
#pragma unroll
                for (int mbk = 0; mbk < 2; ++mbk)
#pragma unroll
                    for (int g = 0; g < 4; ++g) {
                        float s4 = mbk ? (p1[4 * g] + p1[4 * g + 1]) + (p1[4 * g + 2] + p1[4 * g + 3]) : (p0[4 * g] + p0[4 * g + 1]) + (p0[4 * g + 2] + p0[4 * g + 3]);
                        float la = mbk ? p1[4 * g + 3] : p0[4 * g + 3];
                        s4 += shx<8>(s4); s4 += shx<16>(s4); la += shx<8>(la); la += shx<16>(la);
                        const int gi = tile * 16 + 8 * mbk + 2 * g + hi;
                        if (r32 < 8) { S4[gi] = s4; L4[gi] = la; }
                    }
            } else {
                softmax_tile(p0, p1, o0, o1, m, l, i == 0);
                pv_tile(o0, o1, buf + KBUF, p0, p1, lane);
            }
        }
        if (i + 1 < nt) tile_store(lds + ((i + 1) & 1) * STG, kr, vr, tid);
        __syncthreads();
    }
}

__device__ __forceinline__ void nsa_unit(const bf16* __restrict__ P, const float* __restrict__ G, const float* __restrict__ tab, const bf16* __restrict__ KVcb, bf16* __restrict__ MIX,
                                         int b, int jq, int tid, LAS unsigned char* lds) {
    NsaCtx c; c.b = b; c.jq = jq; c.tid = tid; c.lane = tid & 63; c.wid = __builtin_amdgcn_readfirstlane(tid >> 6); c.r32 = c.lane & 31; c.hi = c.lane >> 5;
    const int qi = c.r32 & 7, hh = c.r32 >> 3, hi = c.hi, lane = c.lane;
    c.tq = jq * 64 + c.wid * 8 + qi;
    c.Pb = P + (size_t)b * SEQ * DINP; c.Kcb = KVcb + (size_t)b * 512 * 64; c.Vcb = KVcb + ((size_t)NB + b) * 512 * 64;
    c.mk0 = c.mk1 = c.mk2 = c.mk3 = 0u;
    const size_t rowq = (size_t)b * SEQ + c.tq;
    bf16x8 qf[4];
#pragma unroll
    for (int ks = 0; ks < 4; ++ks) qf[ks] = scale_frag(*(const bf16x8*)(P + rowq * DINP + C_NQ + hh * 64 + ks * 16 + hi * 8), SCL2);
    const float g0 = sigmoidf_(G[rowq * 32 + 8 + hh]), g1 = sigmoidf_(G[rowq * 32 + 12 + hh]), g2 = sigmoidf_(G[rowq * 32 + 16 + hh]);
    f32x16 a0, a1;
    {
        const int ncvmax = min(4 * jq + 3, NCMP), nct = (ncvmax + 63) >> 6;
        f32x16 o0, o1;
#pragma unroll
        for (int r = 0; r < 16; ++r) { o0[r] = zf_(); o1[r] = o0[r]; }
        float m = NEGBIG, l = 0.f;
        nsa_tiles<0>(c, lds, qf, nct, o0, o1, m, l, 0.f);
        l += shx<32>(l);
        const float pre = (l > 0.f) ? rcpf_(l) : 0.f;
        nsa_tiles<1>(c, lds, qf, nct, o0, o1, m, l, pre);
#pragma unroll
        for (int r = 0; r < 16; ++r) { a0[r] = g0 * o0[r]; a1[r] = g0 * o1[r]; }
    }
    {
        LAS unsigned* sm = (LAS unsigned*)(lds + NSA_SM_OFF);
        for (int q = 0; q < 8; ++q) {
            LAS const float* S4 = (LAS const float*)(lds + NSA_S4_OFF) + (c.wid * 8 + q) * 128; LAS const float* L4 = (LAS const float*)(lds + NSA_L4_OFF) + (c.wid * 8 + q) * 128;
            float v0, v1;
            { const int n = lane; const bool causal = n <= jq, forced = causal && (n == 0 || n >= jq - 1);
              float im = 0.f; if (causal) { im = S4[n]; if (n > 0) im += L4[n - 1]; }
              v0 = forced ? 1e9f : (causal ? im : -1e30f); }
            { const int n = lane + 64; const bool causal = n <= jq, forced = causal && (n >= jq - 1);
              float im = 0.f; if (causal) { im = S4[n] + L4[n - 1]; }
              v1 = forced ? 1e9f : (causal ? im : -1e30f); }
            unsigned long long sel0 = 0ull, sel1 = 0ull;
            for (int k = 0; k < 16; ++k) { const float mx = wave_max(fmaxf(v0, v1));
                const unsigned long long b0 = __ballot(v0 == mx);
                if (b0) { const int idx = __ffsll((long long)b0) - 1; sel0 |= 1ull << idx; if (lane == idx) v0 = -3.0e38f; }
                else { const unsigned long long b1 = __ballot(v1 == mx); const int idx = __ffsll((long long)b1) - 1; sel1 |= 1ull << idx; if (lane == idx) v1 = -3.0e38f; } }
            if (lane == 0) { sm[(c.wid * 8 + q) * 4 + 0] = (unsigned)sel0; sm[(c.wid * 8 + q) * 4 + 1] = (unsigned)(sel0 >> 32); sm[(c.wid * 8 + q) * 4 + 2] = (unsigned)sel1; sm[(c.wid * 8 + q) * 4 + 3] = (unsigned)(sel1 >> 32); }
        }
        __builtin_amdgcn_s_waitcnt(0xc07f); __builtin_amdgcn_wave_barrier();
        c.mk0 = sm[(c.wid * 8 + qi) * 4 + 0]; c.mk1 = sm[(c.wid * 8 + qi) * 4 + 1]; c.mk2 = sm[(c.wid * 8 + qi) * 4 + 2]; c.mk3 = sm[(c.wid * 8 + qi) * 4 + 3];
    }
    LAS float* stash = (LAS float*)(lds + NSA_S4_OFF) + c.wid * 1024 + lane;
    LAS float* stash2 = (LAS float*)(lds + NSA_L4_OFF) + c.wid * 1024 + lane;
#pragma unroll
    for (int r = 0; r < 16; ++r) { stash[r * 64] = a0[r]; stash2[r * 64] = a1[r]; }
    {
        const u32x4v qw = __builtin_bit_cast(u32x4v, qf[0]); u32x4v w;
#pragma unroll
        for (int e = 0; e < 4; ++e) {
            float y[2];
#pragma unroll
            for (int k = 0; k < 2; ++k) { const int j = 2 * e + k; const float x = k ? __builtin_bit_cast(float, qw[e] & 0xffff0000u) : __builtin_bit_cast(float, qw[e] << 16); const float other = shx<32>(x);
                const float cs = tab[c.tq * 16 + j], sn = tab[c.tq * 16 + 8 + j]; y[k] = hi ? (x * cs + other * sn) : (x * cs - other * sn); }
            w[e] = cvtpk(y[0], y[1]);
        }
        qf[0] = __builtin_bit_cast(bf16x8, w);
    }
    {
        f32x16 o0, o1;
#pragma unroll
        for (int r = 0; r < 16; ++r) { o0[r] = zf_(); o1[r] = o0[r]; }
        float m = 0.f, l = 0.f;
        nsa_tiles<2>(c, lds, qf, jq + 1, o0, o1, m, l, 0.f);
        l += shx<32>(l);
        const float sc = g1 * rcpf_(l);
#pragma unroll
        for (int r = 0; r < 16; ++r) { stash[r * 64] = fmaf(sc, o0[r], stash[r * 64]); stash2[r * 64] = fmaf(sc, o1[r], stash2[r * 64]); }
    }
    {
        f32x16 o0, o1;
#pragma unroll
        for (int r = 0; r < 16; ++r) { o0[r] = zf_(); o1[r] = o0[r]; }
        float m = 0.f, l = 0.f;
        nsa_tiles<3>(c, lds, qf, (jq < 8 ? jq : 8) + 1, o0, o1, m, l, 0.f);
        l += shx<32>(l);
        const float sc = g2 * rcpf_(l);
#pragma unroll
        for (int r = 0; r < 16; ++r) { a0[r] = fmaf(sc, o0[r], stash[r * 64]); a1[r] = fmaf(sc, o1[r], stash2[r * 64]); }
    }
    bf16* op = MIX + rowq * DM + 768 + hh * 64 + 4 * hi;
#pragma unroll
    for (int g = 0; g < 4; ++g) {
        uint2 w0, w1;
        w0.x = cvtpk(a0[4 * g], a0[4 * g + 1]); w0.y = cvtpk(a0[4 * g + 2], a0[4 * g + 3]);
        w1.x = cvtpk(a1[4 * g], a1[4 * g + 1]); w1.y = cvtpk(a1[4 * g + 2], a1[4 * g + 3]);
        *(uint2*)(op + 8 * g) = w0; *(uint2*)(op + 32 + 8 * g) = w1;
    }
}


constexpr int MQ_PITCH = 272, MV_PITCH = 320;
constexpr int ML_G_OFF = 0;
constexpr int ML_Q_OFF = 4096;
constexpr int ML_K_OFF = ML_Q_OFF + 64 * MQ_PITCH;
constexpr int ML_V_OFF = ML_K_OFF + 64 * MV_PITCH;
constexpr int ML_END = ML_V_OFF + 64 * MV_PITCH;
static_assert(ML_END <= 131072, "mlstm LDS");
constexpr float KSCALE = 0.08838834764831845f;

__device__ __forceinline__ void qk2_rows(const bf16* __restrict__ P, const float* __restrict__ cw, bf16* __restrict__ QK2, int bid, int G, int tid) {
    const int ch = tid & 127, c0 = ch * 8;
    float tp[4][8];
#pragma unroll
    for (int j = 0; j < 4; ++j) { const float4 a = *(const float4*)(cw + j * 1024 + c0), b4 = *(const float4*)(cw + j * 1024 + c0 + 4);
        tp[j][0] = a.x; tp[j][1] = a.y; tp[j][2] = a.z; tp[j][3] = a.w; tp[j][4] = b4.x; tp[j][5] = b4.y; tp[j][6] = b4.z; tp[j][7] = b4.w; }
    const float sc = (c0 >= 512) ? KSCALE : 1.f;
    for (int row0 = bid * 4 + (tid >> 7); row0 < T; row0 += G * 16) {
        u32x4v w[4][4];
#pragma unroll
        for (int q = 0; q < 4; ++q) { const int row = row0 + q * G * 4, t = row & (SEQ - 1);
#pragma unroll
            for (int j = 0; j < 4; ++j) { w[q][j] = u32x4v{0u, 0u, 0u, 0u}; if (row < T && t - 3 + j >= 0) w[q][j] = *(const u32x4v*)(P + (size_t)(row - 3 + j) * DINP + c0); } }
#pragma unroll
        for (int q = 0; q < 4; ++q) { const int row = row0 + q * G * 4;
            float y[8];
#pragma unroll
            for (int e = 0; e < 8; ++e) y[e] = 0.f;
#pragma unroll
            for (int j = 0; j < 4; ++j)
#pragma unroll
                for (int e = 0; e < 4; ++e) { y[2 * e] = fmaf(tp[j][2 * e], __builtin_bit_cast(float, w[q][j][e] << 16), y[2 * e]); y[2 * e + 1] = fmaf(tp[j][2 * e + 1], __builtin_bit_cast(float, w[q][j][e] & 0xffff0000u), y[2 * e + 1]); }
#pragma unroll
            for (int e = 0; e < 8; ++e) y[e] = y[e] * rcpf_(1.f + __expf(-y[e])) * sc;
            u32x4v o; o[0] = cvtpk(y[0], y[1]); o[1] = cvtpk(y[2], y[3]); o[2] = cvtpk(y[4], y[5]); o[3] = cvtpk(y[6], y[7]);
            if (row < T) *(u32x4v*)(QK2 + (size_t)row * 1024 + c0) = o; }
    }
}

struct MlRaw { u32x4v q[2], k[2], v[2]; float gf, gi; };
template <bool WITH_Q> __device__ __forceinline__ void ml_load(MlRaw& r, const bf16* __restrict__ P, const bf16* __restrict__ QK2, const float* __restrict__ G, const float* __restrict__ bif, int u, int tid) {
    const int c = u & 127, h = (u >> 7) & 3, b = u >> 9, row0 = b * SEQ + c * 64, s = tid >> 3;
#pragma unroll
    for (int pass = 0; pass < 2; ++pass) { const int ch = (tid & 7) + 8 * pass;
        if (WITH_Q) r.q[pass] = *(const u32x4v*)(QK2 + (size_t)(row0 + s) * 1024 + h * 128 + ch * 8);
        r.k[pass] = *(const u32x4v*)(QK2 + (size_t)(row0 + s) * 1024 + 512 + h * 128 + ch * 8);
        r.v[pass] = *(const u32x4v*)(P + (size_t)(row0 + s) * DINP + C_MV + h * 128 + ch * 8); }
    if (tid < 64) { r.gf = G[(size_t)(row0 + tid) * 32 + 4 + h] + bif[4 + h]; r.gi = G[(size_t)(row0 + tid) * 32 + h] + bif[h]; }
}
__device__ __forceinline__ void mlstm_gates(const MlRaw& r, int tid, LAS float* gs) {
    if (tid < 64) { gs[tid] = log_sigmoidf_(r.gf); gs[128 + tid] = r.gi; }
    __syncthreads();
    if (tid < 64) { float a = 0.f; for (int s = 0; s <= tid; ++s) a += gs[s]; gs[64 + tid] = a; }
    __syncthreads();
}

__device__ __forceinline__ void mlstm_m1_phase(const bf16* __restrict__ P, const bf16* __restrict__ QK2, const float* __restrict__ G, const float* __restrict__ bif,
                                               bf16* __restrict__ CT, float* __restrict__ nst, float* __restrict__ dec, int bid, int Gd, int tid, LAS unsigned char* lds) {
    const int lane = tid & 63, wid = __builtin_amdgcn_readfirstlane(tid >> 6), hi = lane >> 5;
    LAS float* gs = (LAS float*)(lds + ML_G_OFF);
    MlRaw raw;
    if (bid < 2048) ml_load<false>(raw, P, QK2, G, bif, bid, tid);
    for (int u = bid; u < 2048; u += Gd) {
        mlstm_gates(raw, tid, gs);
        if (tid == 0) dec[u] = __expf(gs[64 + 63]);
        {
            const int s = tid >> 3; const float ws = __expf(gs[64 + 63] - gs[64 + s] + gs[128 + s]);
#pragma unroll
            for (int pass = 0; pass < 2; ++pass) { const int ch = (tid & 7) + 8 * pass; u32x4v w;
#pragma unroll
                for (int e = 0; e < 4; ++e) w[e] = cvtpk(__builtin_bit_cast(float, raw.k[pass][e] << 16) * ws, __builtin_bit_cast(float, raw.k[pass][e] & 0xffff0000u) * ws);
                *(LAS u32x4v*)(lds + ML_K_OFF + s * MV_PITCH + ch * 16) = w;
                *(LAS u32x4v*)(lds + ML_V_OFF + s * MV_PITCH + ch * 16) = raw.v[pass]; }
        }
        if (u + Gd < 2048) ml_load<false>(raw, P, QK2, G, bif, u + Gd, tid);
        __syncthreads();
        const int g = lane >> 4, i = lane & 15;
        const int mb = wid >> 1, nb0 = 2 * (wid & 1);
        f32x16 acc0, acc1;
#pragma unroll
        for (int r = 0; r < 16; ++r) { acc0[r] = zf_(); acc1[r] = acc0[r]; }
        LAS const unsigned char* trb = lds + (4 * hi + (i >> 2)) * MV_PITCH + (16 * (g & 1) + 4 * (i & 3)) * 2;
#pragma unroll
        for (int ks = 0; ks < 4; ++ks) {
            const s16x4 alo = lds_tr(trb + ML_K_OFF + ks * 16 * MV_PITCH + mb * 64), ahi = lds_tr(trb + ML_K_OFF + ks * 16 * MV_PITCH + 8 * MV_PITCH + mb * 64);
            const bf16x8 af = {alo[0], alo[1], alo[2], alo[3], ahi[0], ahi[1], ahi[2], ahi[3]};
            const s16x4 b0lo = lds_tr(trb + ML_V_OFF + ks * 16 * MV_PITCH + nb0 * 64), b0hi = lds_tr(trb + ML_V_OFF + ks * 16 * MV_PITCH + 8 * MV_PITCH + nb0 * 64);
            const s16x4 b1lo = lds_tr(trb + ML_V_OFF + ks * 16 * MV_PITCH + (nb0 + 1) * 64), b1hi = lds_tr(trb + ML_V_OFF + ks * 16 * MV_PITCH + 8 * MV_PITCH + (nb0 + 1) * 64);
            const bf16x8 bf0 = {b0lo[0], b0lo[1], b0lo[2], b0lo[3], b0hi[0], b0hi[1], b0hi[2], b0hi[3]}, bf1 = {b1lo[0], b1lo[1], b1lo[2], b1lo[3], b1hi[0], b1hi[1], b1hi[2], b1hi[3]};
            acc0 = __builtin_amdgcn_mfma_f32_32x32x16_bf16(af, bf0, acc0, 0, 0, 0);
            acc1 = __builtin_amdgcn_mfma_f32_32x32x16_bf16(af, bf1, acc1, 0, 0, 0);
        }
        bf16* ct = CT + (size_t)u * 16384;
#pragma unroll
        for (int gq = 0; gq < 4; ++gq) { const int d0 = 32 * mb + 8 * gq + 4 * hi;
            uint2 w0, w1; w0.x = cvtpk(acc0[4 * gq], acc0[4 * gq + 1]); w0.y = cvtpk(acc0[4 * gq + 2], acc0[4 * gq + 3]); w1.x = cvtpk(acc1[4 * gq], acc1[4 * gq + 1]); w1.y = cvtpk(acc1[4 * gq + 2], acc1[4 * gq + 3]);
            *(uint2*)(ct + (size_t)(32 * nb0 + (lane & 31)) * 128 + d0) = w0; *(uint2*)(ct + (size_t)(32 * (nb0 + 1) + (lane & 31)) * 128 + d0) = w1; }
        if (tid < 128) { float a = 0.f; for (int s = 0; s < 64; ++s) a += bf2f(*(LAS const bf16*)(lds + ML_K_OFF + s * MV_PITCH + tid * 2)); nst[(size_t)u * 128 + tid] = a; }
        __syncthreads();
    }
}
__device__ __forceinline__ void mlstm_scan(bf16* __restrict__ CT, float* __restrict__ nst, const float* __restrict__ dec, int item, int tid) {
    const int bh = item / 9, part = item % 9;
    if (part < 8) {
        bf16* base = CT + (size_t)bh * 128 * 16384 + (part * 512 + tid) * 4;
        float C[4] = {0.f, 0.f, 0.f, 0.f};
        for (int c0 = 0; c0 < 128; c0 += 16) {
            uint2 w[16];
#pragma unroll
            for (int k = 0; k < 16; ++k) w[k] = *(const uint2*)(base + (size_t)(c0 + k) * 16384);
#pragma unroll
            for (int k = 0; k < 16; ++k) { const float a = dec[bh * 128 + c0 + k];
                uint2 o; o.x = cvtpk(C[0], C[1]); o.y = cvtpk(C[2], C[3]); *(uint2*)(base + (size_t)(c0 + k) * 16384) = o;
                C[0] = fmaf(a, C[0], __builtin_bit_cast(float, w[k].x << 16)); C[1] = fmaf(a, C[1], __builtin_bit_cast(float, w[k].x & 0xffff0000u));
                C[2] = fmaf(a, C[2], __builtin_bit_cast(float, w[k].y << 16)); C[3] = fmaf(a, C[3], __builtin_bit_cast(float, w[k].y & 0xffff0000u)); }
        }
    } else if (tid < 128) {
        float* base = nst + (size_t)bh * 128 * 128 + tid; float C = 0.f;
        for (int c = 0; c < 128; ++c) { const float dC = base[(size_t)c * 128]; base[(size_t)c * 128] = C; C = dec[bh * 128 + c] * C + dC; }
    }
}

__device__ __forceinline__ void mlstm_m3_phase(const bf16* __restrict__ P, const bf16* __restrict__ QK2, const float* __restrict__ G, const float* __restrict__ bif,
                                               const bf16* __restrict__ CT, const float* __restrict__ nst, const float* __restrict__ mnorm, bf16* __restrict__ MIX, int bid, int Gd, int tid, LAS unsigned char* lds) {
    const int lane = tid & 63, wid = __builtin_amdgcn_readfirstlane(tid >> 6), hi = lane >> 5, r32 = lane & 31;
    LAS float* gs = (LAS float*)(lds + ML_G_OFF);
    MlRaw raw;
    if (bid < 2048) ml_load<true>(raw, P, QK2, G, bif, bid, tid);
    for (int u = bid; u < 2048; u += Gd) {
    const int c = u & 127, h = (u >> 7) & 3, b = u >> 9, t0 = c * 64;
    if (tid >= 128 && tid < 256) gs[256 + tid - 128] = nst[(size_t)u * 128 + tid - 128];
    mlstm_gates(raw, tid, gs);
    {
        const int s = tid >> 3;
#pragma unroll
        for (int pass = 0; pass < 2; ++pass) { const int ch = (tid & 7) + 8 * pass;
            *(LAS u32x4v*)(lds + ML_Q_OFF + s * MQ_PITCH + ch * 16) = raw.q[pass];
            *(LAS u32x4v*)(lds + ML_K_OFF + s * MQ_PITCH + ch * 16) = raw.k[pass];
            *(LAS u32x4v*)(lds + ML_V_OFF + s * MV_PITCH + ch * 16) = raw.v[pass]; }
    }
    if (u + Gd < 2048) ml_load<true>(raw, P, QK2, G, bif, u + Gd, tid);
    __syncthreads();
    const int tb = wid & 1, eb = wid >> 1, t = 32 * tb + r32;
    bf16x8 qf[8];
#pragma unroll
    for (int ks = 0; ks < 8; ++ks) qf[ks] = *(LAS const bf16x8*)(lds + ML_Q_OFF + t * MQ_PITCH + ks * 32 + hi * 16);
    f32x16 ni;
#pragma unroll
    for (int r = 0; r < 16; ++r) ni[r] = zf_();
    { const bf16* ctp = CT + (size_t)u * 16384 + (size_t)(32 * eb + r32) * 128 + hi * 8;
      bf16x8 cf[8];
#pragma unroll
      for (int ks = 0; ks < 8; ++ks) cf[ks] = *(const bf16x8*)(ctp + ks * 16);
#pragma unroll
      for (int ks = 0; ks < 8; ++ks) ni = __builtin_amdgcn_mfma_f32_32x32x16_bf16(cf[ks], qf[ks], ni, 0, 0, 0); }
    f32x16 p0, p1;
#pragma unroll
    for (int r = 0; r < 16; ++r) { p0[r] = zf_(); p1[r] = p0[r]; }
    { LAS const unsigned char* ka = lds + ML_K_OFF + r32 * MQ_PITCH + hi * 16;
#pragma unroll
      for (int ks = 0; ks < 8; ++ks) { const bf16x8 a0 = *(LAS const bf16x8*)(ka + ks * 32); p0 = __builtin_amdgcn_mfma_f32_32x32x16_bf16(a0, qf[ks], p0, 0, 0, 0); }
      if (tb == 1) {
#pragma unroll
          for (int ks = 0; ks < 8; ++ks) { const bf16x8 a1 = *(LAS const bf16x8*)(ka + 32 * MQ_PITCH + ks * 32); p1 = __builtin_amdgcn_mfma_f32_32x32x16_bf16(a1, qf[ks], p1, 0, 0, 0); } } }
    const float bt = gs[64 + t], Ft = __expf(bt);
    float dsum = 0.f;
#pragma unroll
    for (int r = 0; r < 16; ++r) { const int s0 = crow(r, hi);
        { const float w = (s0 <= t) ? __expf(bt - gs[64 + s0] + gs[128 + s0]) : 0.f; p0[r] *= w; dsum += p0[r]; }
        { const int s1 = s0 + 32; const float w = (s1 <= t) ? __expf(bt - gs[64 + s1] + gs[128 + s1]) : 0.f; p1[r] *= w; dsum += p1[r]; } }
    float qn = 0.f;
#pragma unroll
    for (int ks = 0; ks < 8; ++ks)
#pragma unroll
        for (int j = 0; j < 8; ++j) qn = fmaf(bf2f((bf16)qf[ks][j]), gs[256 + ks * 16 + hi * 8 + j], qn);
    dsum += shx<32>(dsum); qn += shx<32>(qn);
    const float den = dsum + Ft * qn, inv = rcpf_(fmaxf(fabsf(den), 1.f));
    f32x16 na;
#pragma unroll
    for (int r = 0; r < 16; ++r) na[r] = zf_();
    { const int g = lane >> 4, i = lane & 15;
      LAS const unsigned char* trb = lds + ML_V_OFF + (4 * hi + (i >> 2)) * MV_PITCH + (16 * (g & 1) + 4 * (i & 3)) * 2 + eb * 64;
#pragma unroll
      for (int ss = 0; ss < 4; ++ss) { if (ss >= 2 && tb == 0) break;
          unsigned w[4];
#pragma unroll
          for (int e = 0; e < 4; ++e) { const int r = 8 * (ss & 1) + 2 * e; w[e] = (ss < 2) ? cvtpk(p0[r], p0[r + 1]) : cvtpk(p1[r], p1[r + 1]); }
          const u32x4v wv = {w[0], w[1], w[2], w[3]}; const bf16x8 pf = __builtin_bit_cast(bf16x8, wv);
          const s16x4 lo = lds_tr(trb + ss * 16 * MV_PITCH), hi4 = lds_tr(trb + ss * 16 * MV_PITCH + 8 * MV_PITCH);
          const bf16x8 vt = {lo[0], lo[1], lo[2], lo[3], hi4[0], hi4[1], hi4[2], hi4[3]};
          na = __builtin_amdgcn_mfma_f32_32x32x16_bf16(vt, pf, na, 0, 0, 0); } }
    float ssq = 0.f;
#pragma unroll
    for (int r = 0; r < 16; ++r) { na[r] = (na[r] + Ft * ni[r]) * inv; ssq += na[r] * na[r]; }
    ssq += shx<32>(ssq);
    if (hi == 0) gs[384 + eb * 64 + t] = ssq;
    __syncthreads();
    const float rstd = rsqrtf((gs[384 + t] + gs[384 + 64 + t] + gs[384 + 128 + t] + gs[384 + 192 + t]) * (1.f / 128.f) + EPS);
    const size_t row = (size_t)b * SEQ + t0 + t;
#pragma unroll
    for (int gq = 0; gq < 4; ++gq) { const int cc = h * 128 + 32 * eb + 8 * gq + 4 * hi;
        const uint2 ow = *(const uint2*)(P + row * DINP + C_MO + cc); const float4 mn = *(const float4*)(mnorm + cc);
        const float o0 = sigmoidf_(__builtin_bit_cast(float, ow.x << 16)), o1 = sigmoidf_(__builtin_bit_cast(float, ow.x & 0xffff0000u)), o2 = sigmoidf_(__builtin_bit_cast(float, ow.y << 16)), o3 = sigmoidf_(__builtin_bit_cast(float, ow.y & 0xffff0000u));
        uint2 w; w.x = cvtpk(na[4 * gq] * rstd * mn.x * o0, na[4 * gq + 1] * rstd * mn.y * o1); w.y = cvtpk(na[4 * gq + 2] * rstd * mn.z * o2, na[4 * gq + 3] * rstd * mn.w * o3);
        *(uint2*)(MIX + row * DM + cc) = w; }
    __syncthreads();
    }
}


typedef float f32x4v __attribute__((ext_vector_type(4)));
__device__ __forceinline__ void compress_item(const bf16* __restrict__ P, const bf16* __restrict__ w1t  , const float* __restrict__ c1  , const float* __restrict__ w2  ,
                                              const float* __restrict__ kg0, bf16* __restrict__ KVcb, int item, int tid, LAS unsigned char* lds) {
    const int lane = tid & 63, wid = __builtin_amdgcn_readfirstlane(tid >> 6), hi = lane >> 5, r32 = lane & 31;
    const int kv = item >> 5, b = (item >> 3) & 3, i0 = (item & 7) * 64;
    const int rb = wid & 1, cb = wid >> 1;
    const int irow = min(i0 + 32 * rb + r32, NCMP - 1);
    const bf16* xa = P + ((size_t)b * SEQ + 16 * irow) * DINP + (kv ? C_NVC : C_NKC) + hi * 8;
    const bf16* wb = w1t + ((size_t)kv * 128 + 32 * cb + r32) * 2048 + hi * 8;
    f32x16 acc;
#pragma unroll
    for (int r = 0; r < 16; ++r) acc[r] = zf_();
    for (int p0 = 0; p0 < 32; p0 += 4) {
        bf16x8 af[16], bfr[16];
#pragma unroll
        for (int q = 0; q < 16; ++q) { const int p = p0 + (q >> 2), dq = q & 3;
            af[q] = *(const bf16x8*)(xa + (size_t)p * DINP + dq * 16); bfr[q] = *(const bf16x8*)(wb + p * 64 + dq * 16); }
#pragma unroll
        for (int q = 0; q < 16; ++q) acc = __builtin_amdgcn_mfma_f32_32x32x16_bf16(af[q], bfr[q], acc, 0, 0, 0);
    }
    LAS float* hid = (LAS float*)lds;
    { LAS f32x4v* w2s = (LAS f32x4v*)(lds + 64 * 132 * 4); const f32x4v* w2g = (const f32x4v*)(w2 + (size_t)kv * 128 * 64);
#pragma unroll
      for (int q = 0; q < 4; ++q) w2s[tid + 512 * q] = w2g[tid + 512 * q]; }
    { const float cj = c1[kv * 128 + 32 * cb + r32];
#pragma unroll
      for (int r = 0; r < 16; ++r) { const float a = acc[r] + cj; hid[(32 * rb + crow(r, hi)) * 132 + 32 * cb + r32] = a * rcpf_(1.f + __expf(-a)); } }
    __syncthreads();
    {
        const int il = tid >> 3, d0 = (tid & 7) * 8;
        float o[8];
#pragma unroll
        for (int e = 0; e < 8; ++e) o[e] = 0.f;
        LAS const float* wp = (LAS const float*)(lds + 64 * 132 * 4) + d0;
#pragma unroll 8
        for (int j = 0; j < 128; ++j) { const float hv = hid[il * 132 + j]; const f32x4v wa = *(LAS const f32x4v*)(wp + j * 64), wb4 = *(LAS const f32x4v*)(wp + j * 64 + 4);
            o[0] = fmaf(hv, wa[0], o[0]); o[1] = fmaf(hv, wa[1], o[1]); o[2] = fmaf(hv, wa[2], o[2]); o[3] = fmaf(hv, wa[3], o[3]);
            o[4] = fmaf(hv, wb4[0], o[4]); o[5] = fmaf(hv, wb4[1], o[5]); o[6] = fmaf(hv, wb4[2], o[6]); o[7] = fmaf(hv, wb4[3], o[7]); }
        if (kv == 0) { float ss = 0.f;
#pragma unroll
            for (int e = 0; e < 8; ++e) ss += o[e] * o[e];
            ss += shx<1>(ss); ss += shx<2>(ss); ss += shx<4>(ss);
            const float rstd = rsqrtf(ss * (1.f / 64.f) + EPS);
#pragma unroll
            for (int e = 0; e < 8; ++e) o[e] *= rstd * kg0[d0 + e]; }
        const int i = i0 + il;
        if (i >= NCMP) {
#pragma unroll
            for (int e = 0; e < 8; ++e) o[e] = 0.f; }
        u32x4v w; w[0] = cvtpk(o[0], o[1]); w[1] = cvtpk(o[2], o[3]); w[2] = cvtpk(o[4], o[5]); w[3] = cvtpk(o[6], o[7]);
        *(u32x4v*)(KVcb + (((size_t)kv * NB + b) * 512 + i) * 64 + d0) = w;
    }
    __syncthreads();
}
__device__ __forceinline__ void cmp_c1_item(const float* __restrict__ pe, const float* __restrict__ w1, float* __restrict__ c1, int item, int tid, LAS unsigned char* lds) {
    const int lk = item >> 4, j0 = (item & 15) * 8, jj = tid & 7, kk = tid >> 3;
    const float* pp = pe + (size_t)lk * 2048; const float* ww = w1 + (size_t)lk * 2048 * 128 + j0 + jj;
    float a = 0.f;
#pragma unroll 8
    for (int k = kk; k < 2048; k += 64) a = fmaf(pp[k], ww[(size_t)k * 128], a);
    LAS float* red = (LAS float*)lds;
    red[tid] = a;
    __syncthreads();
    if (tid < 8) { float s = 0.f; for (int q = 0; q < 64; ++q) s += red[q * 8 + tid]; c1[lk * 128 + j0 + tid] = s; }
    __syncthreads();
}

#define XB_TMO      128
#define XB_XCNT(j)  (256  + 64 * (j))
#define XB_XSUB(j)  (1280 + 64 * (j))
#define XB_XGEN(j)  (2304 + 64 * (j))
#define XB_TOP      3328
#define XB_TOPGEN   3392
#define XCD_BAR_WORDS 3456
#define XB_SPIN_CAP (1u << 22)

__device__ __forceinline__ unsigned xb_ld(unsigned* p)              { return __hip_atomic_load(p, __ATOMIC_RELAXED, __HIP_MEMORY_SCOPE_AGENT); }
__device__ __forceinline__ unsigned xb_add(unsigned* p, unsigned v) { return __hip_atomic_fetch_add(p, v, __ATOMIC_RELAXED, __HIP_MEMORY_SCOPE_AGENT); }
__device__ __forceinline__ unsigned xb_xcc_id() { return (unsigned)__builtin_amdgcn_s_getreg((3 << 11) | 20) & 0xFu; }
#define XB_SPIN(cond, bar) do { unsigned _sp = 0; while (cond) { __builtin_amdgcn_s_sleep(1); \
    if ((++_sp & 255u) == 0u) { if (xb_ld(&(bar)[XB_TMO])) break; if (_sp > XB_SPIN_CAP) { atomicAdd(&(bar)[XB_TMO], 1u); break; } } } } while (0)

struct XcdBarrier {
    unsigned* bar; unsigned x;
    volatile LAS unsigned* st;
};

__device__ __forceinline__ XcdBarrier xcd_barrier_post(unsigned* bar, volatile LAS unsigned* st) {
    XcdBarrier b; b.bar = bar; b.x = xb_xcc_id(); b.st = st;
    if (threadIdx.x == 0) (void)xb_add(&bar[XB_XCNT(b.x)], 1u);
    return b;
}
__device__ __forceinline__ void xcd_barrier_complete(unsigned* bar, unsigned x, unsigned& nloc, unsigned& nx) {
    const unsigned G = gridDim.x * gridDim.y * gridDim.z;
    unsigned sum, cnt, mine, sp = 0u;
    for (;;) {
        sum = 0u; cnt = 0u; mine = 0u;
#pragma unroll
        for (unsigned j = 0; j < 16; ++j) { const unsigned c = xb_ld(&bar[XB_XCNT(j)]); sum += c; cnt += (c > 0u) ? 1u : 0u; mine = (j == x) ? c : mine; }
        if (sum == G) break;
        __builtin_amdgcn_s_sleep(1);
        if ((++sp & 255u) == 0u) { if (xb_ld(&bar[XB_TMO])) break; if (sp > XB_SPIN_CAP) { atomicAdd(&bar[XB_TMO], 1u); break; } }
    }
    nloc = mine > 0u ? mine : 1u; nx = cnt > 0u ? cnt : 1u;
}

__device__ __forceinline__ void xcd_barrier(const XcdBarrier& b) {
    asm volatile("s_waitcnt vmcnt(0)" ::: "memory");
    __syncthreads();
    if (threadIdx.x == 0) {
        unsigned* bar = b.bar;
        __builtin_amdgcn_s_waitcnt(0);
        unsigned nloc = b.st[0], nx = b.st[1];
        if (nloc == 0u) { xcd_barrier_complete(bar, b.x, nloc, nx); b.st[0] = nloc; b.st[1] = nx; }
        const unsigned old = xb_add(&bar[XB_XSUB(b.x)], 1u);
        const unsigned gen = old / nloc;
        if (old + 1u == (gen + 1u) * nloc) {
            __builtin_amdgcn_fence(__ATOMIC_RELEASE, "agent");
            asm volatile("s_waitcnt vmcnt(0)" ::: "memory");
            const unsigned og = xb_add(&bar[XB_TOP], 1u);
            const unsigned tg = og / nx;
            if (og + 1u == (tg + 1u) * nx) xb_add(&bar[XB_TOPGEN], 1u);
            else XB_SPIN(xb_ld(&bar[XB_TOPGEN]) == tg, bar);
            __builtin_amdgcn_fence(__ATOMIC_ACQUIRE, "agent");
            xb_add(&bar[XB_XGEN(b.x)], 1u);
            asm volatile("s_waitcnt vmcnt(0)" ::: "memory");
        } else {
            XB_SPIN(xb_ld(&bar[XB_XGEN(b.x)]) == gen, bar);
            __builtin_amdgcn_fence(__ATOMIC_ACQUIRE, "agent");
            asm volatile("s_waitcnt vmcnt(0)" ::: "memory");
        }
    }
    __syncthreads();
}


constexpr size_t MiB = 1u << 20;
constexpr size_t W_LAYER = (size_t)(DINP + DM + DFF) * DM + (size_t)DM * DFF;
constexpr size_t WS_W = 0;
constexpr size_t WS_HM = 52 * MiB;
constexpr size_t WS_G = 116 * MiB;
constexpr size_t WS_SMALL = 120 * MiB;
constexpr size_t WS_TAB = WS_SMALL, WS_KMEAN = WS_SMALL + 512 * 1024, WS_KVC = WS_SMALL + 1 * MiB, WS_NST = WS_SMALL + 2 * MiB, WS_DEC = WS_SMALL + 3 * MiB, WS_KVCB = WS_SMALL + 3 * MiB + 512 * 1024;
constexpr size_t WS_SSP = 476 * MiB;
constexpr size_t WS_BAR = WS_SMALL + 3 * MiB + 64 * 1024;
constexpr size_t WS_W1T = 50 * MiB, WS_C1 = WS_SMALL + 3 * MiB + 16 * 1024;
constexpr size_t WS_P = 124 * MiB;
constexpr size_t WS_C = 348 * MiB;
constexpr size_t WS_U = WS_P;
constexpr size_t WS_END = 478 * MiB;
static_assert(W_LAYER * 2 * DEPTH <= 50 * MiB && WS_W1T + (size_t)DEPTH * 2 * 128 * 2048 * 2 <= 52 * MiB, "weights");
static_assert((size_t)T * DINP * 2 == 224 * MiB && (size_t)T * DFF * 2 == 256 * MiB, "sizes");

#ifndef DUP_GEMM
#define DUP_GEMM 1
#endif
#ifndef DUP_M1
#define DUP_M1 1
#endif
#ifndef DUP_MOBA
#define DUP_MOBA 1
#endif
#ifndef DUP_NSA
#define DUP_NSA 1
#endif
#ifndef DUP_M3
#define DUP_M3 1
#endif
#ifndef DUP_CMP
#define DUP_CMP 1
#endif
struct Params { const float* in[16]; float* out; unsigned char* ws; };
static_assert(sizeof(Params) == 18 * 8, "kernarg layout: in[k] at 8k, out at 128, ws at 136");
constexpr int LDS_BYTES = 147456;

__global__ void __launch_bounds__(512, 2) hybrid_fwd(Params prm) {
    extern __shared__ __attribute__((aligned(16))) unsigned char lds[];
    cg::grid_group grid = cg::this_grid();
    constexpr int NPH = 1 + DEPTH * 8;
    volatile LAS unsigned* xst = (volatile LAS unsigned*)((LAS unsigned char*)lds + 131072 + 1024);
    if (threadIdx.x < 2) xst[threadIdx.x] = 0u;
    __syncthreads();
    (void)xcd_barrier_post((unsigned*)(prm.ws + WS_BAR), xst);
    for (int ph = 0; ph < NPH; ++ph) {
        int tid = threadIdx.x; asm volatile("" : "+v"(tid));
        int G = gridDim.x, bid = blockIdx.x; asm volatile("" : "+s"(G), "+s"(bid));
        const int half = tid >> 8, t256 = tid & 255, lane = tid & 63, wid = __builtin_amdgcn_readfirstlane(tid >> 6);
        unsigned char* smh = lds + half * 65536;
        const __attribute__((address_space(4))) unsigned char* ka = (const __attribute__((address_space(4))) unsigned char*)__builtin_amdgcn_kernarg_segment_ptr(); asm volatile("" : "+s"(ka));
#define KARG(T_, off) (*(T_ const __attribute__((address_space(4)))*)(ka + (off)))
#define IN(k) KARG(const float*, 8 * (k))
        unsigned char* ws = KARG(unsigned char*, 8 * 17); float* out = KARG(float*, 8 * 16);
        bf16* Wb = (bf16*)(ws + WS_W); bf16* HM = (bf16*)(ws + WS_HM); float* Gt = (float*)(ws + WS_G); float* tab = (float*)(ws + WS_TAB); float* kmean = (float*)(ws + WS_KMEAN);
        float* KVc = (float*)(ws + WS_KVC); float* nst = (float*)(ws + WS_NST); float* dec = (float*)(ws + WS_DEC); bf16* KVcb = (bf16*)(ws + WS_KVCB); bf16* W1t = (bf16*)(ws + WS_W1T); float* C1 = (float*)(ws + WS_C1); bf16* P = (bf16*)(ws + WS_P); bf16* CT = (bf16*)(ws + WS_C); bf16* QK2 = (bf16*)(ws + WS_C + 64 * MiB); bf16* XB = QK2  ; unsigned long long* SSA = (unsigned long long*)(ws + WS_SSP); unsigned long long* SSB = SSA + T;     bf16* U = (bf16*)(ws + WS_U);
        const int vb = bid * 2 + half, NVB = G * 2;
        const int gwv = bid * 8 + wid, NGW = G * 8;
        const int l = ph == 0 ? 0 : (ph - 1) / 8, j = ph == 0 ? -1 : (ph - 1) % 8;
        const float* x = IN(0);
        const float* xin = l == 0 ? x : out;
        const bf16* WinT = Wb + l * W_LAYER; const bf16* WoT = WinT + (size_t)DINP * DM; const bf16* W1T = WoT + (size_t)DM * DM; const bf16* W2T = W1T + (size_t)DFF * DM;
        if (ph == 0) {
            const float* w_in = IN(1); const float* w_out = IN(11); const float* w_ff1 = IN(14); const float* w_ff2 = IN(15);
            for (int ll = 0; ll < DEPTH; ++ll) {
                bf16* WinT_ = Wb + ll * W_LAYER; bf16* WoT_ = WinT_ + (size_t)DINP * DM; bf16* W1T_ = WoT_ + (size_t)DM * DM; bf16* W2T_ = W1T_ + (size_t)DFF * DM;
                for (int mt = 0; mt < 4; ++mt) {
                    const float* W; int K, N, NP, mode; bf16* WT;
                    const float* gk = nullptr;
                    if (mt == 0) { W = w_in + (size_t)ll * DM * DIN; K = DM; N = DIN; NP = DINP; WT = WinT_; mode = 1; gk = IN(12) + ll * DM; }
                    else if (mt == 1) { W = w_out + (size_t)ll * DM * DM; K = DM; N = DM; NP = DM; WT = WoT_; mode = 0; }
                    else if (mt == 2) { W = w_ff1 + (size_t)ll * DM * DFF; K = DM; N = DFF; NP = DFF; WT = W1T_; mode = 0; gk = IN(13) + ll * DM; }
                    else { W = w_ff2 + (size_t)ll * DFF * DM; K = DFF; N = DM; NP = DM; WT = W2T_; mode = 0; }
                    const int nit = (NP / 64) * (K / 64);
                    for (int it0 = 0; it0 < nit; it0 += NVB) { const int it = it0 + vb; ph_convert_w(W, K, N, NP, WT, mode, it, it < nit, t256, (float*)smh, gk); }
                }
            }
            for (int lk = 0; lk < DEPTH * 2; ++lk) {
                const int nit = 2 * 32;
                for (int it0 = 0; it0 < nit; it0 += NVB) { const int it = it0 + vb; ph_convert_w(IN(9) + (size_t)lk * 2048 * 128, 2048, 128, 128, W1t + (size_t)lk * 128 * 2048, 0, it, it < nit, t256, (float*)smh); }
            }
            for (int it = bid; it < 64; it += G) cmp_c1_item(IN(8), IN(9), C1, it, tid, (LAS unsigned char*)lds);
            for (int i = bid * 512 + tid; i < SEQ * 8; i += G * 512) { const int pos = i >> 3, f = i & 7;
                float c_, s_; rope_cs(pos, f, c_, s_);
                tab[pos * 16 + f] = c_; tab[pos * 16 + 8 + f] = s_; }
            for (int row = gwv; row < T; row += NGW) ph_x_row(x, XB, SSA, row, lane);
        } else if (j == 0 || j >= 5) {
            pg8::Gemm g; pg8::EpiAny E; int N; const bool last = (l + 1 == DEPTH);
            if (j == 0) { g = pg8::Gemm{XB, WinT, T, DINP, DM}; N = DINP; E = pg8::EpiAny{0, true, P, DINP, Gt, C_GATE, nullptr, nullptr, nullptr, SSA}; }
            else if (j == 5) { g = pg8::Gemm{HM, WoT, T, DM, DM}; N = DM; E = pg8::EpiAny{2, false, nullptr, DM, nullptr, 0, xin, out, XB, SSB}; }
            else if (j == 6) { g = pg8::Gemm{XB, W1T, T, DFF, DM}; N = DFF; E = pg8::EpiAny{1, true, U, DFF, nullptr, 0, nullptr, nullptr, nullptr, SSB}; }
            else { g = pg8::Gemm{U, W2T, T, DM, DFF}; N = DM; E = pg8::EpiAny{2, false, nullptr, DM, nullptr, 0, out, out, last ? nullptr : XB, SSA}; }
            pg8::StaticOrder S; S.init(T, N, G, bid);
            for (int rep = 0; rep < ((j == 0 || j == 6) ? DUP_GEMM : 1); ++rep) pg8::gemm_phase<pg8::EpiAny, pg8::StaticOrder, true, true>((PG8_LAS unsigned char*)lds, g, S, E, tid);
        } else if (j == 1) {
            for (int rep = 0; rep < DUP_CMP; ++rep) for (int it = bid; it < 64; it += G) compress_item(P, W1t + (size_t)l * 2 * 128 * 2048, C1 + l * 256, IN(10) + (size_t)l * 2 * 128 * 64, IN(7) + l * 192, KVcb, it, tid, (LAS unsigned char*)lds);
            for (int it0 = 0; it0 < 128 * 14; it0 += NVB) { const int it = it0 + vb; ph_prep(P, tab, IN(5) + l * 128, IN(6) + l * 64, IN(7) + l * 192, kmean, it, it < 128 * 14, t256, (float*)smh); }
            qk2_rows(P, IN(3) + (size_t)l * 4 * 1024, QK2, bid, G, tid);
            for (int i = bid * 512 + tid; i < 2 * T; i += G * 512) SSA[i] = 0ull;
        } else if (j == 2) {
            for (int rep = 0; rep < DUP_M1; ++rep) mlstm_m1_phase(P, QK2, Gt, IN(2) + l * 8, CT, nst, dec, bid, G, tid, (LAS unsigned char*)lds);
            for (int rep = 0; rep < DUP_MOBA; ++rep) for (int pu = bid; pu < 256; pu += G) { const int bh = pu >> 4, s = pu & 15;
                moba_unit(P, kmean, HM, bh >> 2, bh & 3, 31 - s, tid, (LAS unsigned char*)lds); moba_unit(P, kmean, HM, bh >> 2, bh & 3, s, tid, (LAS unsigned char*)lds); }
        } else if (j == 3) {
            for (int it = bid; it < 16 * 9; it += G) mlstm_scan(CT, nst, dec, it, tid);
            for (int rep = 0; rep < DUP_NSA; ++rep) for (int pu = bid; pu < 256; pu += G) { const int b_ = pu >> 6, s = pu & 63;
                nsa_unit(P, Gt, tab, KVcb, HM, b_, 127 - s, tid, (LAS unsigned char*)lds); nsa_unit(P, Gt, tab, KVcb, HM, b_, s, tid, (LAS unsigned char*)lds); }
        } else {
            for (int rep = 0; rep < DUP_M3; ++rep) mlstm_m3_phase(P, QK2, Gt, IN(2) + l * 8, CT, nst, IN(4) + l * 512, HM, bid, G, tid, (LAS unsigned char*)lds);
        }
        if (ph + 1 < NPH) { if (ph == 0) grid.sync(); else { XcdBarrier xbar; xbar.bar = (unsigned*)(ws + WS_BAR); xbar.x = xb_xcc_id(); xbar.st = xst; xcd_barrier(xbar); } }
    }
#undef IN
#undef KARG
}

extern "C" void kernel_launch(void* const* d_in, const int* in_sizes, int n_in, void* d_out, int out_size, void* d_ws, size_t ws_size, hipStream_t stream) {
    static int grid = 0;
    if (grid == 0) {
        if (n_in != 16 || in_sizes[0] != T * DM || out_size != T * DM || ws_size < WS_END) { fprintf(stderr, "kernel_launch: unexpected shapes / workspace %zu < %zu\n", ws_size, (size_t)WS_END); grid = -1; return; }
        int dev = 0, cus = 0, per_cu = 0;
        if (hipGetDevice(&dev) != hipSuccess || hipDeviceGetAttribute(&cus, hipDeviceAttributeMultiprocessorCount, dev) != hipSuccess) { grid = -1; return; }
        if (hipFuncSetAttribute((const void*)hybrid_fwd, hipFuncAttributeMaxDynamicSharedMemorySize, LDS_BYTES) != hipSuccess) { fprintf(stderr, "kernel_launch: hipFuncSetAttribute failed\n"); grid = -1; return; }
        if (hipOccupancyMaxActiveBlocksPerMultiprocessor(&per_cu, (const void*)hybrid_fwd, 512, LDS_BYTES) != hipSuccess || per_cu < 1) { fprintf(stderr, "kernel_launch: occupancy query failed (%d)\n", per_cu); grid = -1; return; }
        grid = cus * per_cu;
        fprintf(stderr, "kernel_launch: grid %d (%d CUs x %d)\n", grid, cus, per_cu);
    }
    if (grid < 0) return;
    if (hipMemsetAsync((char*)d_ws + WS_BAR, 0, XCD_BAR_WORDS * 4, stream) != hipSuccess) { fprintf(stderr, "kernel_launch: memset failed\n"); return; }
    Params p{};
    for (int i = 0; i < 16; ++i) p.in[i] = (const float*)d_in[i];
    p.out = (float*)d_out; p.ws = (unsigned char*)d_ws;
    void* args[] = {&p};
    hipError_t e = hipLaunchCooperativeKernel((const void*)hybrid_fwd, dim3(grid), dim3(512), args, LDS_BYTES, stream);
    if (e != hipSuccess) fprintf(stderr, "kernel_launch: cooperative launch failed: %s (grid %d)\n", hipGetErrorString(e), grid);
}
```

Before: 3.645 ms.

## Software-pipeline MoBA/NSA attention with static max bound replacing online softmax rescale

Replaces the per-tile MoBA and NSA selection/window attention loops with a generic software-pipelined attn_pipe. It splits K and V staging so the QK of the next tile overlaps the PV of the current one, with loads issued two to three tiles ahead. The online-softmax running max and rescale are replaced by a fixed per-row bound computed from the query norm and the qk-norm gain. This removes the max/rescale work but risks overflow or underflow if the bound is loose. Gate values move to LDS to save registers, and several asm barriers on tid steer register allocation.

```diff
diff --git a/kernel.hip b/kernel.hip
--- a/kernel.hip
+++ b/kernel.hip
@@ -782,18 +782,131 @@
     l += s0 + s1;
 }
 
-constexpr int MOBA_KM_OFF = 2 * STG, MOBA_TL_OFF = MOBA_KM_OFF + 32 * 64 * 4, MOBA_UW_OFF = MOBA_TL_OFF + 132 * 4;
-__device__ __forceinline__ void moba_unit(const bf16* __restrict__ P, const float* __restrict__ kmean, bf16* __restrict__ MIX, int b, int h, int qb, int tid, LAS unsigned char* lds) {
+
+constexpr int PV_OFF = 2 * KBUF, PIPE_BYTES = 2 * KBUF + 2 * VBUF;
+__device__ __forceinline__ void k_store(LAS unsigned char* lds, int slot, const u32x4v& kr, int t) { *(LAS u32x4v*)(lds + slot * KBUF + (t >> 3) * KROW + (t & 7) * 16) = kr; }
+__device__ __forceinline__ void v_store(LAS unsigned char* lds, int voff, const u32x4v& vr, int t) { *(LAS u32x4v*)(lds + PV_OFF + voff + (t >> 3) * VROW + (t & 7) * 16) = vr; }
+__device__ __forceinline__ u32x4v kv_load(const bf16* base, int stride, int t) { return *(const u32x4v*)(base + (size_t)(t >> 3) * stride + (t & 7) * 8); }
+__device__ __forceinline__ void pv_frag(f32x16& o0, f32x16& o1, LAS const unsigned char* vb, const bf16x8 (&pf)[4], int lane) {
+    const int g = lane >> 4, i = lane & 15, hi = lane >> 5;
+    LAS const unsigned char* base = vb + (4 * hi + (i >> 2)) * VROW + (16 * (g & 1) + 4 * (i & 3)) * 2;
+#pragma unroll
+    for (int s = 0; s < 4; ++s)
+#pragma unroll
+        for (int mb = 0; mb < 2; ++mb) {
+            const s16x4 lo = lds_tr(base + s * 16 * VROW + mb * 64), hi4 = lds_tr(base + s * 16 * VROW + 8 * VROW + mb * 64);
+            const bf16x8 vt = {lo[0], lo[1], lo[2], lo[3], hi4[0], hi4[1], hi4[2], hi4[3]};
+            if (mb == 0) o0 = __builtin_amdgcn_mfma_f32_32x32x16_bf16(vt, pf[s], o0, 0, 0, 0);
+            else o1 = __builtin_amdgcn_mfma_f32_32x32x16_bf16(vt, pf[s], o1, 0, 0, 0);
+        }
+}
+__device__ __forceinline__ void exp_pack(f32x16& p0, f32x16& p1, float& l, bf16x8 (&pf)[4]) {
+    float s0 = 0.f, s1 = 0.f;
+#pragma unroll
+    for (int r = 0; r < 16; ++r) { p0[r] = __builtin_amdgcn_exp2f(p0[r]); p1[r] = __builtin_amdgcn_exp2f(p1[r]); s0 += p0[r]; s1 += p1[r]; }
+    l += s0 + s1;
+#pragma unroll
+    for (int s = 0; s < 4; ++s) { u32x4v w;
+#pragma unroll
+        for (int e = 0; e < 4; ++e) { const int r = 8 * (s & 1) + 2 * e; w[e] = (s < 2) ? cvtpk(p0[r], p0[r + 1]) : cvtpk(p1[r], p1[r + 1]); }
+        pf[s] = __builtin_bit_cast(bf16x8, w); }
+}
+template <class Pol>
+__device__ __forceinline__ void attn_step_gen(const Pol& pol, int t, bool doqk, LAS unsigned char* lds, const bf16x8 (&qf)[4], float negm, f32x16& pc0, f32x16& pc1,
+                                              f32x16& o0, f32x16& o1, float& l, int tid, int lane, int r32, int hi) {
+    const int nt = pol.nt;
+    u32x4v kr, vr;
+    const bool ldk = (t + 2 < nt), ldv = (t + 1 < nt);
+    if (ldk) kr = kv_load(pol.kptr(t + 2), pol.stride, tid);
+    if (ldv) vr = kv_load(pol.vptr(t + 1), pol.stride, tid);
+    f32x16 pn0, pn1; bf16x8 pf[4];
+    if (doqk) { qk_tile(pn0, pn1, lds + ((t + 1) & 1) * KBUF, qf, r32, hi, pol.rowsel(t + 1) ? negm : NEGBIG); pol.mask(t + 1, pn0, pn1); }
+    exp_pack(pc0, pc1, l, pf);
+    pv_frag(o0, o1, lds + PV_OFF + (t & 1) * VBUF, pf, lane);
+    if (ldk) k_store(lds, t & 1, kr, tid);
+    if (ldv) v_store(lds, ((t + 1) & 1) * VBUF, vr, tid);
+    __syncthreads();
+    if (doqk) { pc0 = pn0; pc1 = pn1; }
+}
+template <class Pol>
+__device__ __forceinline__ void attn_step_fast(const Pol& pol, int t, LAS unsigned char* lds, const bf16x8 (&qf)[4], float negm, f32x16& pc0, f32x16& pc1, f32x16& pn0, f32x16& pn1,
+                                               f32x16& o0, f32x16& o1, float& l, u32x4v& kld, u32x4v& vld, const u32x4v& kst, const u32x4v& vst,
+                                               int tid, int lane, int r32, int hi) {
+    const int nt = pol.nt, tk = (t + 3 < nt) ? t + 3 : nt - 1, tv = (t + 2 < nt) ? t + 2 : nt - 1;
+    kld = kv_load(pol.kptr(tk), pol.stride, tid); vld = kv_load(pol.vptr(tv), pol.stride, tid);
+    bf16x8 pf[4];
+    qk_tile(pn0, pn1, lds + ((t + 1) & 1) * KBUF, qf, r32, hi, pol.rowsel(t + 1) ? negm : NEGBIG);
+    exp_pack(pc0, pc1, l, pf);
+    pv_frag(o0, o1, lds + PV_OFF + (t & 1) * VBUF, pf, lane);
+    k_store(lds, t & 1, kst, tid);
+    v_store(lds, ((t + 1) & 1) * VBUF, vst, tid);
+    __syncthreads();
+}
+template <class Pol>
+__device__ __forceinline__ void attn_pipe(const Pol& pol, LAS unsigned char* lds, const bf16x8 (&qf)[4], float negm, f32x16& o0, f32x16& o1, float& l, int tid) {
+    const int lane = tid & 63, r32 = lane & 31, hi = lane >> 5, nt = pol.nt;
+    {
+        const u32x4v k0 = kv_load(pol.kptr(0), pol.stride, tid), v0 = kv_load(pol.vptr(0), pol.stride, tid);
+        u32x4v k1 = k0; if (nt > 1) k1 = kv_load(pol.kptr(1), pol.stride, tid);
+        k_store(lds, 0, k0, tid); v_store(lds, 0, v0, tid); if (nt > 1) k_store(lds, 1, k1, tid);
+    }
+    __syncthreads();
+    f32x16 pc0, pc1;
+    qk_tile(pc0, pc1, lds, qf, r32, hi, pol.rowsel(0) ? negm : NEGBIG); pol.mask(0, pc0, pc1);
+    int t = 0;
+    for (; t < nt - 1 && t + 1 < pol.nmask; ++t)
+        attn_step_gen(pol, t, true, lds, qf, negm, pc0, pc1, o0, o1, l, tid, lane, r32, hi);
+    if (t < nt - 1) {
+        const int tk0 = (t + 2 < nt) ? t + 2 : nt - 1;
+        u32x4v ka = kv_load(pol.kptr(tk0), pol.stride, tid), va = kv_load(pol.vptr(t + 1), pol.stride, tid), kb, vb;
+        f32x16 pd0, pd1;
+        for (; t + 1 < nt - 1; t += 2) {
+            attn_step_fast(pol, t, lds, qf, negm, pc0, pc1, pd0, pd1, o0, o1, l, kb, vb, ka, va, tid, lane, r32, hi);
+            attn_step_fast(pol, t + 1, lds, qf, negm, pd0, pd1, pc0, pc1, o0, o1, l, ka, va, kb, vb, tid, lane, r32, hi);
+        }
+        if (t < nt - 1) {
+            attn_step_fast(pol, t, lds, qf, negm, pc0, pc1, pd0, pd1, o0, o1, l, kb, vb, ka, va, tid, lane, r32, hi);
+            pc0 = pd0; pc1 = pd1; ++t;
+        }
+    }
+    attn_step_gen(pol, nt - 1, false, lds, qf, negm, pc0, pc1, o0, o1, l, tid, lane, r32, hi);
+}
+__device__ __forceinline__ float row_negm(const bf16x8 (&qf)[4], float kmax) {
+    float ss = 0.f;
+#pragma unroll
+    for (int ks = 0; ks < 4; ++ks) { const u32x4v w = __builtin_bit_cast(u32x4v, qf[ks]);
+#pragma unroll
+        for (int e = 0; e < 4; ++e) { const float a = __builtin_bit_cast(float, w[e] << 16), b = __builtin_bit_cast(float, w[e] & 0xffff0000u); ss += a * a + b * b; } }
+    ss += shx<32>(ss);
+    return -(__builtin_sqrtf(ss) * kmax);
+}
+__device__ __forceinline__ float gain_kmax(const float* g, int lane) { return wave_max(fabsf(g[lane])) * (8.0f * 1.02f); }
+
+constexpr int MOBA_KM_OFF = PIPE_BYTES, MOBA_TL_OFF = MOBA_KM_OFF + 32 * 64 * 4, MOBA_UW_OFF = MOBA_TL_OFF + 132 * 4;
+struct MobaPol {
+    int nt, nmask, stride, own, tq, hi; unsigned selbits; const bf16* Pk; const bf16* Pv; LAS const int* tl;
+    __device__ __forceinline__ const bf16* kptr(int i) const { return Pk + (size_t)tl[i] * 64 * DINP; }
+    __device__ __forceinline__ const bf16* vptr(int i) const { return Pv + (size_t)tl[i] * 64 * DINP; }
+    __device__ __forceinline__ bool rowsel(int i) const { const int blk = tl[i] >> 2; return blk == own || ((selbits >> blk) & 1u); }
+    __device__ __forceinline__ void mask_(int i, f32x16& p0, f32x16& p1) const {
+        const int tile = tl[i];
+        if ((tile >> 2) == own) { const int kbase = tile * 64;
+#pragma unroll
+            for (int r = 0; r < 16; ++r) { const int k0 = kbase + crow(r, hi); p0[r] = (k0 <= tq) ? p0[r] : NEGBIG; p1[r] = (k0 + 32 <= tq) ? p1[r] : NEGBIG; } }
+    }
+    __device__ __forceinline__ void mask(int i, f32x16& p0, f32x16& p1) const { mask_(i, p0, p1); }
+};
+__device__ __forceinline__ void moba_unit(const bf16* __restrict__ P, const float* __restrict__ kmean, const float* __restrict__ kgain, bf16* __restrict__ MIX, int b, int h, int qb, int tid, LAS unsigned char* lds) {
+    asm volatile("" : "+v"(tid));
     const int lane = tid & 63, wid = __builtin_amdgcn_readfirstlane(tid >> 6), r32 = lane & 31, hi = lane >> 5;
     LAS float* km = (LAS float*)(lds + MOBA_KM_OFF); LAS int* tl = (LAS int*)(lds + MOBA_TL_OFF); LAS unsigned* uw = (LAS unsigned*)(lds + MOBA_UW_OFF);
     const int own = qb, tq = qb * 256 + wid * 32 + r32;
     const size_t rowq = (size_t)b * SEQ + tq;
     const bf16* Pb = P + (size_t)b * SEQ * DINP;
-    u32x4v kr, vr;
-    { TileSrc s{Pb + (size_t)(own * 256) * DINP + C_BK + h * 64, Pb + (size_t)(own * 256) * DINP + C_BV + h * 64, DINP}; tile_load(kr, vr, s, tid); }
     bf16x8 qf[4];
 #pragma unroll
     for (int ks = 0; ks < 4; ++ks) qf[ks] = *(const bf16x8*)(P + rowq * DINP + C_BQ + h * 64 + ks * 16 + hi * 8);
+    const float kmax = gain_kmax(kgain, lane);
     for (int e = tid; e < own * 64; e += 512) km[e] = kmean[(((size_t)b * 4 + h) * 32) * 64 + e];
     __syncthreads();
     unsigned mask = 0u;
@@ -820,39 +933,20 @@
     { unsigned um = mask;
       um |= shxu<1>(um); um |= shxu<2>(um); um |= shxu<4>(um); um |= shxu<8>(um); um |= shxu<16>(um); um |= shxu<32>(um);
       if (lane == 0) uw[wid] = um; }
-    tile_store(lds, kr, vr, tid);
     __syncthreads();
     if (tid == 0) { unsigned um = 0u; for (int w = 0; w < 8; ++w) um |= uw[w];
         int cnt = 0; for (int s = 0; s < 4; ++s) tl[cnt++] = own * 4 + s;
         for (int n = 0; n < own; ++n) if ((um >> n) & 1u) for (int s = 0; s < 4; ++s) tl[cnt++] = n * 4 + s;
         tl[131] = cnt; }
     __syncthreads();
-    const int nt = tl[131];
 #pragma unroll
     for (int ks = 0; ks < 4; ++ks) qf[ks] = scale_frag(qf[ks], SCL2);
     f32x16 o0, o1;
 #pragma unroll
     for (int r = 0; r < 16; ++r) { o0[r] = zf_(); o1[r] = o0[r]; }
-    float mref = 0.f, l = 0.f;
-    for (int i = 0; i < nt; ++i) {
-        const int tile = tl[i];
-        if (i + 1 < nt) { const int nx = tl[i + 1]; TileSrc s{Pb + (size_t)(nx * 64) * DINP + C_BK + h * 64, Pb + (size_t)(nx * 64) * DINP + C_BV + h * 64, DINP}; tile_load(kr, vr, s, tid); }
-        LAS const unsigned char* buf = lds + (i & 1) * STG;
-        const int blk = tile >> 2, kbase = tile * 64;
-        const bool sel = (blk == own) || ((mask >> blk) & 1u);
-        if (__any(sel)) {
-            f32x16 p0, p1;
-            qk_tile(p0, p1, buf, qf, r32, hi, sel ? -mref : NEGBIG);
-            if (blk == own) {
-#pragma unroll
-                for (int r = 0; r < 16; ++r) { const int k0 = kbase + crow(r, hi); p0[r] = (k0 <= tq) ? p0[r] : NEGBIG; p1[r] = (k0 + 32 <= tq) ? p1[r] : NEGBIG; }
-            }
-            softmax_tile(p0, p1, o0, o1, mref, l, i == 0);
-            pv_tile(o0, o1, buf + KBUF, p0, p1, lane);
-        }
-        if (i + 1 < nt) tile_store(lds + ((i + 1) & 1) * STG, kr, vr, tid);
-        __syncthreads();
-    }
+    float l = 0.f;
+    MobaPol pol; pol.nt = tl[131]; pol.nmask = 4; pol.stride = DINP; pol.own = own; pol.tq = tq; pol.hi = hi; pol.selbits = mask; pol.Pk = Pb + C_BK + h * 64; pol.Pv = Pb + C_BV + h * 64; pol.tl = tl;
+    attn_pipe(pol, lds, qf, row_negm(qf, kmax), o0, o1, l, tid);
     l += shx<32>(l);
     const float inv = rcpf_(l);
     bf16* op = MIX + rowq * DM + 512 + h * 64 + 4 * hi;
@@ -865,7 +959,7 @@
     }
 }
 
-constexpr int NSA_S4_OFF = 2 * STG, NSA_L4_OFF = NSA_S4_OFF + 8 * 8 * 128 * 4, NSA_SM_OFF = NSA_L4_OFF + 8 * 8 * 128 * 4;
+constexpr int NSA_S4_OFF = PIPE_BYTES, NSA_L4_OFF = NSA_S4_OFF + 8 * 8 * 128 * 4, NSA_SM_OFF = NSA_L4_OFF + 8 * 8 * 128 * 4;
 struct NsaCtx { const bf16* Pb; const bf16* Kcb; const bf16* Vcb; int b, jq, tid, lane, wid, r32, hi, tq; unsigned mk0, mk1, mk2, mk3; };
 
 template <int MODE>
@@ -940,8 +1034,35 @@
     }
 }
 
-__device__ __forceinline__ void nsa_unit(const bf16* __restrict__ P, const float* __restrict__ G, const float* __restrict__ tab, const bf16* __restrict__ KVcb, bf16* __restrict__ MIX,
+struct NsaSelPol {
+    int nt, nmask, stride, jq, tq, hi; unsigned long long mlo, mhi; const bf16* Pk; const bf16* Pv;
+    __device__ __forceinline__ int tile_of(int i) const { return i == 0 ? jq : i - 1; }
+    __device__ __forceinline__ const bf16* kptr(int i) const { return Pk + (size_t)tile_of(i) * 64 * DINP; }
+    __device__ __forceinline__ const bf16* vptr(int i) const { return Pv + (size_t)tile_of(i) * 64 * DINP; }
+    __device__ __forceinline__ bool rowsel(int i) const { if (i == 0) return true; const int tile = i - 1; const unsigned long long w = tile < 64 ? mlo : mhi; return (w >> (tile & 63)) & 1ull; }
+    __device__ __forceinline__ void mask(int i, f32x16& p0, f32x16& p1) const {
+        if (i == 0) { const int kbase = jq * 64;
+#pragma unroll
+            for (int r = 0; r < 16; ++r) { const int k0 = kbase + crow(r, hi); p0[r] = (k0 <= tq) ? p0[r] : NEGBIG; p1[r] = (k0 + 32 <= tq) ? p1[r] : NEGBIG; } }
+    }
+};
+struct NsaWinPol {
+    int nt, nmask, stride, jq, tq, hi; const bf16* Pk; const bf16* Pv;
+    __device__ __forceinline__ int tile_of(int i) const { return i == 0 ? jq : jq - nt + i; }
+    __device__ __forceinline__ const bf16* kptr(int i) const { return Pk + (size_t)tile_of(i) * 64 * DINP; }
+    __device__ __forceinline__ const bf16* vptr(int i) const { return Pv + (size_t)tile_of(i) * 64 * DINP; }
+    __device__ __forceinline__ bool rowsel(int) const { return true; }
+    __device__ __forceinline__ void mask(int i, f32x16& p0, f32x16& p1) const {
+        const int tile = tile_of(i);
+        if (tile == jq || tile + 8 == jq) { const int kbase = tile * 64;
+#pragma unroll
+            for (int r = 0; r < 16; ++r) { const int k0 = kbase + crow(r, hi);
+                p0[r] = (k0 <= tq && k0 + 511 >= tq) ? p0[r] : NEGBIG; p1[r] = (k0 + 32 <= tq && k0 + 32 + 511 >= tq) ? p1[r] : NEGBIG; } }
+    }
+};
+__device__ __forceinline__ void nsa_unit(const bf16* __restrict__ P, const float* __restrict__ G, const float* __restrict__ tab, const bf16* __restrict__ KVcb, const float* __restrict__ kgain  , bf16* __restrict__ MIX,
                                          int b, int jq, int tid, LAS unsigned char* lds) {
+    asm volatile("" : "+v"(tid));
     NsaCtx c; c.b = b; c.jq = jq; c.tid = tid; c.lane = tid & 63; c.wid = __builtin_amdgcn_readfirstlane(tid >> 6); c.r32 = c.lane & 31; c.hi = c.lane >> 5;
     const int qi = c.r32 & 7, hh = c.r32 >> 3, hi = c.hi, lane = c.lane;
     c.tq = jq * 64 + c.wid * 8 + qi;
@@ -951,7 +1072,8 @@
     bf16x8 qf[4];
 #pragma unroll
     for (int ks = 0; ks < 4; ++ks) qf[ks] = scale_frag(*(const bf16x8*)(P + rowq * DINP + C_NQ + hh * 64 + ks * 16 + hi * 8), SCL2);
-    const float g0 = sigmoidf_(G[rowq * 32 + 8 + hh]), g1 = sigmoidf_(G[rowq * 32 + 12 + hh]), g2 = sigmoidf_(G[rowq * 32 + 16 + hh]);
+    const float g0 = sigmoidf_(G[rowq * 32 + 8 + hh]);
+    { LAS float* gl = (LAS float*)(lds + NSA_SM_OFF + 1024); gl[tid] = sigmoidf_(G[rowq * 32 + 12 + hh]); gl[512 + tid] = sigmoidf_(G[rowq * 32 + 16 + hh]); }
     f32x16 a0, a1;
     {
         const int ncvmax = min(4 * jq + 3, NCMP), nct = (ncvmax + 63) >> 6;
@@ -1007,25 +1129,33 @@
         f32x16 o0, o1;
 #pragma unroll
         for (int r = 0; r < 16; ++r) { o0[r] = zf_(); o1[r] = o0[r]; }
-        float m = 0.f, l = 0.f;
-        nsa_tiles<2>(c, lds, qf, jq + 1, o0, o1, m, l, 0.f);
+        float l = 0.f;
+        NsaSelPol pol; pol.nt = jq + 1; pol.nmask = 1; pol.stride = DINP; pol.jq = jq; pol.tq = c.tq; pol.hi = hi; pol.mlo = (unsigned long long)c.mk0 | ((unsigned long long)c.mk1 << 32); pol.mhi = (unsigned long long)c.mk2 | ((unsigned long long)c.mk3 << 32); pol.Pk = c.Pb + C_NKS; pol.Pv = c.Pb + C_NVS;
+        attn_pipe(pol, lds, qf, row_negm(qf, gain_kmax(kgain + 64, lane)), o0, o1, l, tid);
         l += shx<32>(l);
-        const float sc = g1 * rcpf_(l);
-#pragma unroll
-        for (int r = 0; r < 16; ++r) { stash[r * 64] = fmaf(sc, o0[r], stash[r * 64]); stash2[r * 64] = fmaf(sc, o1[r], stash2[r * 64]); }
+        int t2 = tid; asm volatile("" : "+v"(t2));
+        const float sc = ((LAS const float*)(lds + NSA_SM_OFF + 1024))[t2] * rcpf_(l);
+        LAS float* st1 = (LAS float*)(lds + NSA_S4_OFF) + (t2 >> 6) * 1024 + (t2 & 63); LAS float* st2 = (LAS float*)(lds + NSA_L4_OFF) + (t2 >> 6) * 1024 + (t2 & 63);
+#pragma unroll
+        for (int r = 0; r < 16; ++r) { st1[r * 64] = fmaf(sc, o0[r], st1[r * 64]); st2[r * 64] = fmaf(sc, o1[r], st2[r * 64]); }
     }
     {
         f32x16 o0, o1;
 #pragma unroll
         for (int r = 0; r < 16; ++r) { o0[r] = zf_(); o1[r] = o0[r]; }
-        float m = 0.f, l = 0.f;
-        nsa_tiles<3>(c, lds, qf, (jq < 8 ? jq : 8) + 1, o0, o1, m, l, 0.f);
+        float l = 0.f;
+        NsaWinPol pol; pol.nt = (jq < 8 ? jq : 8) + 1; pol.nmask = 2; pol.stride = DINP; pol.jq = jq; pol.tq = c.tq; pol.hi = hi; pol.Pk = c.Pb + C_NKW; pol.Pv = c.Pb + C_NVW;
+        attn_pipe(pol, lds, qf, row_negm(qf, gain_kmax(kgain + 128, lane)), o0, o1, l, tid);
         l += shx<32>(l);
-        const float sc = g2 * rcpf_(l);
-#pragma unroll
-        for (int r = 0; r < 16; ++r) { a0[r] = fmaf(sc, o0[r], stash[r * 64]); a1[r] = fmaf(sc, o1[r], stash2[r * 64]); }
-    }
-    bf16* op = MIX + rowq * DM + 768 + hh * 64 + 4 * hi;
+        int t2 = tid; asm volatile("" : "+v"(t2));
+        const float sc = ((LAS const float*)(lds + NSA_SM_OFF + 1024))[512 + t2] * rcpf_(l);
+        LAS const float* st1 = (LAS const float*)(lds + NSA_S4_OFF) + (t2 >> 6) * 1024 + (t2 & 63); LAS const float* st2 = (LAS const float*)(lds + NSA_L4_OFF) + (t2 >> 6) * 1024 + (t2 & 63);
+#pragma unroll
+        for (int r = 0; r < 16; ++r) { a0[r] = fmaf(sc, o0[r], st1[r * 64]); a1[r] = fmaf(sc, o1[r], st2[r * 64]); }
+    }
+    int t3 = tid; asm volatile("" : "+v"(t3));
+    const int ln3 = t3 & 63, r3 = ln3 & 31;
+    bf16* op = MIX + ((size_t)b * SEQ + jq * 64 + (t3 >> 6) * 8 + (r3 & 7)) * DM + 768 + (r3 >> 3) * 64 + 4 * (ln3 >> 5);
 #pragma unroll
     for (int g = 0; g < 4; ++g) {
         uint2 w0, w1;
@@ -1046,6 +1176,7 @@
 constexpr float KSCALE = 0.08838834764831845f;
 
 __device__ __forceinline__ void qk2_rows(const bf16* __restrict__ P, const float* __restrict__ cw, bf16* __restrict__ QK2, int bid, int G, int tid) {
+    asm volatile("" : "+v"(tid));
     const int ch = tid & 127, c0 = ch * 8;
     float tp[4][8];
 #pragma unroll
@@ -1093,6 +1224,7 @@
 
 __device__ __forceinline__ void mlstm_m1_phase(const bf16* __restrict__ P, const bf16* __restrict__ QK2, const float* __restrict__ G, const float* __restrict__ bif,
                                                bf16* __restrict__ CT, float* __restrict__ nst, float* __restrict__ dec, int bid, int Gd, int tid, LAS unsigned char* lds) {
+    asm volatile("" : "+v"(tid));
     const int lane = tid & 63, wid = __builtin_amdgcn_readfirstlane(tid >> 6), hi = lane >> 5;
     LAS float* gs = (LAS float*)(lds + ML_G_OFF);
     MlRaw raw;
@@ -1137,6 +1269,7 @@
     }
 }
 __device__ __forceinline__ void mlstm_scan(bf16* __restrict__ CT, float* __restrict__ nst, const float* __restrict__ dec, int item, int tid) {
+    asm volatile("" : "+v"(tid));
     const int bh = item / 9, part = item % 9;
     if (part < 8) {
         bf16* base = CT + (size_t)bh * 128 * 16384 + (part * 512 + tid) * 4;
@@ -1159,6 +1292,7 @@
 
 __device__ __forceinline__ void mlstm_m3_phase(const bf16* __restrict__ P, const bf16* __restrict__ QK2, const float* __restrict__ G, const float* __restrict__ bif,
                                                const bf16* __restrict__ CT, const float* __restrict__ nst, const float* __restrict__ mnorm, bf16* __restrict__ MIX, int bid, int Gd, int tid, LAS unsigned char* lds) {
+    asm volatile("" : "+v"(tid));
     const int lane = tid & 63, wid = __builtin_amdgcn_readfirstlane(tid >> 6), hi = lane >> 5, r32 = lane & 31;
     LAS float* gs = (LAS float*)(lds + ML_G_OFF);
     MlRaw raw;
@@ -1248,6 +1382,7 @@
 typedef float f32x4v __attribute__((ext_vector_type(4)));
 __device__ __forceinline__ void compress_item(const bf16* __restrict__ P, const bf16* __restrict__ w1t  , const float* __restrict__ c1  , const float* __restrict__ w2  ,
                                               const float* __restrict__ kg0, bf16* __restrict__ KVcb, int item, int tid, LAS unsigned char* lds) {
+    asm volatile("" : "+v"(tid));
     const int lane = tid & 63, wid = __builtin_amdgcn_readfirstlane(tid >> 6), hi = lane >> 5, r32 = lane & 31;
     const int kv = item >> 5, b = (item >> 3) & 3, i0 = (item & 7) * 64;
     const int rb = wid & 1, cb = wid >> 1;
@@ -1398,6 +1533,12 @@
 static_assert(W_LAYER * 2 * DEPTH <= 50 * MiB && WS_W1T + (size_t)DEPTH * 2 * 128 * 2048 * 2 <= 52 * MiB, "weights");
 static_assert((size_t)T * DINP * 2 == 224 * MiB && (size_t)T * DFF * 2 == 256 * MiB, "sizes");
 
+#ifndef DUP_PRO
+#define DUP_PRO 1
+#endif
+#ifndef DUP_QK2
+#define DUP_QK2 1
+#endif
 #ifndef DUP_GEMM
 #define DUP_GEMM 1
 #endif
@@ -1431,22 +1572,22 @@
     for (int ph = 0; ph < NPH; ++ph) {
         int tid = threadIdx.x; asm volatile("" : "+v"(tid));
         int G = gridDim.x, bid = blockIdx.x; asm volatile("" : "+s"(G), "+s"(bid));
-        const int half = tid >> 8, t256 = tid & 255, lane = tid & 63, wid = __builtin_amdgcn_readfirstlane(tid >> 6);
-        unsigned char* smh = lds + half * 65536;
+#define PH_LOCALS const int half = tid >> 8, t256 = tid & 255, lane = tid & 63, wid = __builtin_amdgcn_readfirstlane(tid >> 6); unsigned char* smh = lds + half * 65536; \
+        const int vb = bid * 2 + half, NVB = G * 2, gwv = bid * 8 + wid, NGW = G * 8; (void)lane; (void)smh; (void)vb; (void)NVB; (void)gwv; (void)NGW; (void)t256;
         const __attribute__((address_space(4))) unsigned char* ka = (const __attribute__((address_space(4))) unsigned char*)__builtin_amdgcn_kernarg_segment_ptr(); asm volatile("" : "+s"(ka));
 #define KARG(T_, off) (*(T_ const __attribute__((address_space(4)))*)(ka + (off)))
 #define IN(k) KARG(const float*, 8 * (k))
         unsigned char* ws = KARG(unsigned char*, 8 * 17); float* out = KARG(float*, 8 * 16);
         bf16* Wb = (bf16*)(ws + WS_W); bf16* HM = (bf16*)(ws + WS_HM); float* Gt = (float*)(ws + WS_G); float* tab = (float*)(ws + WS_TAB); float* kmean = (float*)(ws + WS_KMEAN);
         float* KVc = (float*)(ws + WS_KVC); float* nst = (float*)(ws + WS_NST); float* dec = (float*)(ws + WS_DEC); bf16* KVcb = (bf16*)(ws + WS_KVCB); bf16* W1t = (bf16*)(ws + WS_W1T); float* C1 = (float*)(ws + WS_C1); bf16* P = (bf16*)(ws + WS_P); bf16* CT = (bf16*)(ws + WS_C); bf16* QK2 = (bf16*)(ws + WS_C + 64 * MiB); bf16* XB = QK2  ; unsigned long long* SSA = (unsigned long long*)(ws + WS_SSP); unsigned long long* SSB = SSA + T;     bf16* U = (bf16*)(ws + WS_U);
-        const int vb = bid * 2 + half, NVB = G * 2;
-        const int gwv = bid * 8 + wid, NGW = G * 8;
         const int l = ph == 0 ? 0 : (ph - 1) / 8, j = ph == 0 ? -1 : (ph - 1) % 8;
         const float* x = IN(0);
         const float* xin = l == 0 ? x : out;
         const bf16* WinT = Wb + l * W_LAYER; const bf16* WoT = WinT + (size_t)DINP * DM; const bf16* W1T = WoT + (size_t)DM * DM; const bf16* W2T = W1T + (size_t)DFF * DM;
         if (ph == 0) {
+            PH_LOCALS
             const float* w_in = IN(1); const float* w_out = IN(11); const float* w_ff1 = IN(14); const float* w_ff2 = IN(15);
+            for (int rep = 0; rep < DUP_PRO; ++rep) {
             for (int ll = 0; ll < DEPTH; ++ll) {
                 bf16* WinT_ = Wb + ll * W_LAYER; bf16* WoT_ = WinT_ + (size_t)DINP * DM; bf16* W1T_ = WoT_ + (size_t)DM * DM; bf16* W2T_ = W1T_ + (size_t)DFF * DM;
                 for (int mt = 0; mt < 4; ++mt) {
@@ -1469,6 +1610,7 @@
                 float c_, s_; rope_cs(pos, f, c_, s_);
                 tab[pos * 16 + f] = c_; tab[pos * 16 + 8 + f] = s_; }
             for (int row = gwv; row < T; row += NGW) ph_x_row(x, XB, SSA, row, lane);
+            }
         } else if (j == 0 || j >= 5) {
             pg8::Gemm g; pg8::EpiAny E; int N; const bool last = (l + 1 == DEPTH);
             if (j == 0) { g = pg8::Gemm{XB, WinT, T, DINP, DM}; N = DINP; E = pg8::EpiAny{0, true, P, DINP, Gt, C_GATE, nullptr, nullptr, nullptr, SSA}; }
@@ -1478,18 +1620,19 @@
             pg8::StaticOrder S; S.init(T, N, G, bid);
             for (int rep = 0; rep < ((j == 0 || j == 6) ? DUP_GEMM : 1); ++rep) pg8::gemm_phase<pg8::EpiAny, pg8::StaticOrder, true, true>((PG8_LAS unsigned char*)lds, g, S, E, tid);
         } else if (j == 1) {
+            PH_LOCALS
             for (int rep = 0; rep < DUP_CMP; ++rep) for (int it = bid; it < 64; it += G) compress_item(P, W1t + (size_t)l * 2 * 128 * 2048, C1 + l * 256, IN(10) + (size_t)l * 2 * 128 * 64, IN(7) + l * 192, KVcb, it, tid, (LAS unsigned char*)lds);
             for (int it0 = 0; it0 < 128 * 14; it0 += NVB) { const int it = it0 + vb; ph_prep(P, tab, IN(5) + l * 128, IN(6) + l * 64, IN(7) + l * 192, kmean, it, it < 128 * 14, t256, (float*)smh); }
-            qk2_rows(P, IN(3) + (size_t)l * 4 * 1024, QK2, bid, G, tid);
-            for (int i = bid * 512 + tid; i < 2 * T; i += G * 512) SSA[i] = 0ull;
+            for (int rep = 0; rep < DUP_QK2; ++rep) qk2_rows(P, IN(3) + (size_t)l * 4 * 1024, QK2, bid, G, tid);
+            { unsigned long long z64 = 0ull; asm volatile("" : "+v"(z64)); for (int i = bid * 512 + tid; i < 2 * T; i += G * 512) SSA[i] = z64; }
         } else if (j == 2) {
             for (int rep = 0; rep < DUP_M1; ++rep) mlstm_m1_phase(P, QK2, Gt, IN(2) + l * 8, CT, nst, dec, bid, G, tid, (LAS unsigned char*)lds);
             for (int rep = 0; rep < DUP_MOBA; ++rep) for (int pu = bid; pu < 256; pu += G) { const int bh = pu >> 4, s = pu & 15;
-                moba_unit(P, kmean, HM, bh >> 2, bh & 3, 31 - s, tid, (LAS unsigned char*)lds); moba_unit(P, kmean, HM, bh >> 2, bh & 3, s, tid, (LAS unsigned char*)lds); }
+                moba_unit(P, kmean, IN(5) + l * 128 + 64, HM, bh >> 2, bh & 3, 31 - s, tid, (LAS unsigned char*)lds); moba_unit(P, kmean, IN(5) + l * 128 + 64, HM, bh >> 2, bh & 3, s, tid, (LAS unsigned char*)lds); }
         } else if (j == 3) {
             for (int it = bid; it < 16 * 9; it += G) mlstm_scan(CT, nst, dec, it, tid);
             for (int rep = 0; rep < DUP_NSA; ++rep) for (int pu = bid; pu < 256; pu += G) { const int b_ = pu >> 6, s = pu & 63;
-                nsa_unit(P, Gt, tab, KVcb, HM, b_, 127 - s, tid, (LAS unsigned char*)lds); nsa_unit(P, Gt, tab, KVcb, HM, b_, s, tid, (LAS unsigned char*)lds); }
+                nsa_unit(P, Gt, tab, KVcb, IN(7) + l * 192, HM, b_, 127 - s, tid, (LAS unsigned char*)lds); nsa_unit(P, Gt, tab, KVcb, IN(7) + l * 192, HM, b_, s, tid, (LAS unsigned char*)lds); }
         } else {
             for (int rep = 0; rep < DUP_M3; ++rep) mlstm_m3_phase(P, QK2, Gt, IN(2) + l * 8, CT, nst, IN(4) + l * 512, HM, bid, G, tid, (LAS unsigned char*)lds);
         }
@@ -1497,6 +1640,7 @@
     }
 #undef IN
 #undef KARG
+#undef PH_LOCALS
 }
 
 extern "C" void kernel_launch(void* const* d_in, const int* in_sizes, int n_in, void* d_out, int out_size, void* d_ws, size_t ws_size, hipStream_t stream) {
```

New measurement: 3.554 ms. 1.03x faster.
